# Performance work log

Hardware: AMD Instinct MI355X
Metric: run time of the kernel (lower is better)

The kernel has to match this reference:

```python
"""Hybrid parallel-branch decoder trunk: DEPTH layers plus a final RMSNorm.

Input  x: (BATCH, SEQ, D_MODEL) float32.
Output y: (BATCH, SEQ, D_MODEL).

Each layer computes h = RMSNorm(x), then one combined input projection of h whose
columns are split among three causal token mixers and the merge-gate logits:
  A: HGRN2 gated linear recurrence with state expansion and a layer-wise forget lower bound
  B: gated DeltaNet (short causal conv on q/k/v, per-head decay, chunked delta rule)
  C: sliding-window (128) grouped-query softmax attention with learned sinks and the
     shared T5 relative-position bucket bias, evaluated in banded 128-query blocks
Each branch output is multiplied by its own SiLU gate path, lifted to D_MODEL, weighted
by a per-channel sigmoid gate computed from h, summed over branches, passed through a
single output projection and added to the residual stream.
"""
import math
import jax, jax.numpy as jnp
from jax import lax
import numpy as np

D_MODEL = 1024
BATCH = 4
SEQ = 4096
DEPTH = 2

BRANCH_WIDTH = D_MODEL // 2
N_BRANCHES = 3
EPS = 1e-6

A_HEADS = 4
A_DK = BRANCH_WIDTH // A_HEADS
A_DV = BRANCH_WIDTH // A_HEADS
A_CHUNK = 64

B_HEADS = 4
B_DK = BRANCH_WIDTH // B_HEADS
B_DV = BRANCH_WIDTH // B_HEADS
B_CONV = 4
B_CONV_CH = B_HEADS * (2 * B_DK + B_DV)
B_CHUNK = 64

C_Q_HEADS = 8
C_KV_HEADS = 2
C_GROUP = C_Q_HEADS // C_KV_HEADS
C_HEAD_DIM = BRANCH_WIDTH // C_Q_HEADS
WINDOW = 128
C_BLOCK = 128
N_BUCKETS = 32
MAX_DISTANCE = 128

IN_WIDTHS = (
    A_HEADS * A_DK, A_HEADS * A_DK, A_HEADS * A_DV, A_HEADS * A_DV,
    B_CONV_CH, B_HEADS * B_DV, B_HEADS, B_HEADS,
    C_Q_HEADS * C_HEAD_DIM, C_KV_HEADS * C_HEAD_DIM,
    C_KV_HEADS * C_HEAD_DIM, C_Q_HEADS * C_HEAD_DIM,
    N_BRANCHES * D_MODEL,
)
N_IN = sum(IN_WIDTHS)


F32 = jnp.float32


def _rmsnorm(x, w):
    x32 = x.astype(F32)
    y = x32 * lax.rsqrt(jnp.mean(x32 * x32, axis=-1, keepdims=True) + EPS)
    return (y * w.astype(F32)).astype(x.dtype)


def _gated_rmsnorm(o, gate, w):
    y = o * lax.rsqrt(jnp.mean(o * o, axis=-1, keepdims=True) + EPS) * w.astype(F32)
    return y * jax.nn.silu(gate)


def _l2norm(t):
    return t * lax.rsqrt(jnp.sum(t * t, axis=-1, keepdims=True) + EPS)


def _causal_conv(x, w):
    return lax.conv_general_dilated(
        x, w[:, None, :].astype(x.dtype), window_strides=(1,), padding=[(B_CONV - 1, 0)],
        dimension_numbers=('NWC', 'WIO', 'NWC'), feature_group_count=x.shape[-1])


def _t5_bucket(dist):
    max_exact = N_BUCKETS // 2
    d_f = jnp.maximum(dist, 1).astype(F32)
    large = max_exact + (jnp.log(d_f / max_exact) / math.log(MAX_DISTANCE / max_exact)
                         * (N_BUCKETS - max_exact)).astype(jnp.int32)
    large = jnp.minimum(large, N_BUCKETS - 1)
    return jnp.where(dist < max_exact, dist, large)


def _band_dist():
    i = jnp.arange(C_BLOCK)[:, None]
    j = jnp.arange(2 * C_BLOCK)[None, :]
    return i + C_BLOCK - j


def _band_bias(rel_bias):
    bucket = _t5_bucket(jnp.maximum(_band_dist(), 0))
    bias = rel_bias.astype(F32)[bucket]
    return bias.transpose(2, 0, 1).reshape(C_KV_HEADS, C_GROUP, C_BLOCK, 2 * C_BLOCK)


def _hgrn2_branch(q, f, i, g, lb, norm_w):
    Bn, S, _ = q.shape
    n = S // A_CHUNK
    q = jax.nn.silu(q.astype(F32))
    z = f.astype(F32)
    log_f = jnp.logaddexp(jnp.log(lb), jnp.log1p(-lb) + jax.nn.log_sigmoid(z))
    k = (1.0 - lb) * jax.nn.sigmoid(-z)

    def chunks(t, d):
        return t.reshape(Bn, n, A_CHUNK, A_HEADS, d).transpose(1, 0, 3, 2, 4)

    qc, kc, gc = chunks(q, A_DK), chunks(k, A_DK), chunks(log_f, A_DK)
    vc = chunks(i.astype(F32), A_DV)
    causal = jnp.tril(jnp.ones((A_CHUNK, A_CHUNK), dtype=bool))[:, :, None]

    def step(state, inp):
        qb, kb, vb, gb = inp
        b = jnp.cumsum(gb, axis=2)
        diff = b[:, :, :, None, :] - b[:, :, None, :, :]
        decay = jnp.exp(jnp.where(causal, diff, -jnp.inf))
        scores = jnp.einsum('bhtk,bhsk,bhtsk->bhts', qb, kb, decay)
        o = (jnp.einsum('bhts,bhsv->bhtv', scores, vb)
             + jnp.einsum('bhtk,bhkv->bhtv', qb * jnp.exp(b), state))
        b_end = b[:, :, -1:, :]
        state = (state * jnp.exp(b_end[:, :, 0, :, None])
                 + jnp.einsum('bhsk,bhsv->bhkv', kb * jnp.exp(b_end - b), vb))
        return state, o

    state0 = jnp.zeros((Bn, A_HEADS, A_DK, A_DV), F32)
    _, o = lax.scan(step, state0, (qc, kc, vc, gc))
    o = o.transpose(1, 0, 3, 2, 4).reshape(Bn, S, A_HEADS, A_DV)
    gate = g.astype(F32).reshape(Bn, S, A_HEADS, A_DV)
    return _gated_rmsnorm(o, gate, norm_w).reshape(Bn, S, A_HEADS * A_DV)


def _gated_deltanet_branch(qkv, z, beta_logit, a_logit, conv_w, a_log, dt_bias, norm_w):
    Bn, S, _ = qkv.shape
    n = S // B_CHUNK
    C = B_CHUNK
    qkv = jax.nn.silu(_causal_conv(qkv, conv_w)).astype(F32)
    q, k, v = jnp.split(qkv, [B_HEADS * B_DK, 2 * B_HEADS * B_DK], axis=-1)
    q = _l2norm(q.reshape(Bn, S, B_HEADS, B_DK)) * (B_DK ** -0.5)
    k = _l2norm(k.reshape(Bn, S, B_HEADS, B_DK))
    v = v.reshape(Bn, S, B_HEADS, B_DV)
    beta = jax.nn.sigmoid(beta_logit.astype(F32))
    g = -jnp.exp(a_log.astype(F32)) * jax.nn.softplus(a_logit.astype(F32) + dt_bias.astype(F32))

    def chunks4(t):
        return t.reshape(Bn, n, C, B_HEADS, t.shape[-1]).transpose(1, 0, 3, 2, 4)

    def chunks3(t):
        return t.reshape(Bn, n, C, B_HEADS).transpose(1, 0, 3, 2)

    qc, kc, vc = chunks4(q), chunks4(k), chunks4(v)
    bc, gcum = chunks3(beta), jnp.cumsum(chunks3(g), axis=-1)
    incl = jnp.tril(jnp.ones((C, C), dtype=bool))
    strict = jnp.tril(jnp.ones((C, C), dtype=bool), k=-1)
    L = jnp.exp(jnp.where(incl, gcum[..., :, None] - gcum[..., None, :], -jnp.inf))
    kb = kc * bc[..., None]
    A = jnp.where(strict, jnp.einsum('nbhtd,nbhsd->nbhts', kb, kc) * L, 0.0)
    eye = jnp.eye(C, dtype=F32)
    T = lax.linalg.triangular_solve(eye + A, jnp.broadcast_to(eye, A.shape),
                                    left_side=True, lower=True, unit_diagonal=True)
    u = T @ (vc * bc[..., None])
    w = T @ (kb * jnp.exp(gcum)[..., None])
    qk = jnp.where(incl, jnp.einsum('nbhtd,nbhsd->nbhts', qc, kc) * L, 0.0)
    q_dec = qc * jnp.exp(gcum)[..., None]
    k_dec = kc * jnp.exp(gcum[..., -1:] - gcum)[..., None]
    g_end = jnp.exp(gcum[..., -1])

    def step(state, inp):
        qk_c, u_c, w_c, qd_c, kd_c, ge_c = inp
        v_new = u_c - jnp.einsum('bhtk,bhkv->bhtv', w_c, state)
        o = (jnp.einsum('bhtk,bhkv->bhtv', qd_c, state)
             + jnp.einsum('bhts,bhsv->bhtv', qk_c, v_new))
        state = state * ge_c[..., None, None] + jnp.einsum('bhsk,bhsv->bhkv', kd_c, v_new)
        return state, o

    state0 = jnp.zeros((Bn, B_HEADS, B_DK, B_DV), F32)
    _, o = lax.scan(step, state0, (qk, u, w, q_dec, k_dec, g_end))
    o = o.transpose(1, 0, 3, 2, 4).reshape(Bn, S, B_HEADS, B_DV)
    gate = z.astype(F32).reshape(Bn, S, B_HEADS, B_DV)
    return _gated_rmsnorm(o, gate, norm_w).reshape(Bn, S, B_HEADS * B_DV)


def _swa_sink_branch(q, k, v, g, sinks, bias_blk):
    Bn, S, _ = q.shape
    nb = S // C_BLOCK
    qb = q.astype(F32).reshape(Bn, nb, C_BLOCK, C_KV_HEADS, C_GROUP, C_HEAD_DIM)

    def band(t):
        t = t.astype(F32).reshape(Bn, S, C_KV_HEADS, C_HEAD_DIM)
        t = jnp.pad(t, ((0, 0), (C_BLOCK, 0), (0, 0), (0, 0)))
        t = t.reshape(Bn, nb + 1, C_BLOCK, C_KV_HEADS, C_HEAD_DIM)
        return jnp.concatenate([t[:, :-1], t[:, 1:]], axis=2)

    kb, vb = band(k), band(v)
    logits = jnp.einsum('bnqhgd,bnkhd->bnhgqk', qb, kb) * (C_HEAD_DIM ** -0.5) + bias_blk
    dist = _band_dist()
    key_pos = jnp.arange(nb)[:, None] * C_BLOCK + jnp.arange(2 * C_BLOCK)[None, :] - C_BLOCK
    mask = ((dist >= 0) & (dist < WINDOW))[None, :, :] & (key_pos >= 0)[:, None, :]
    logits = jnp.where(mask[None, :, None, None], logits, -jnp.inf)
    sink = jnp.broadcast_to(sinks.astype(F32).reshape(C_KV_HEADS, C_GROUP)[:, :, None, None],
                            logits.shape[:-1] + (1,))
    probs = jax.nn.softmax(jnp.concatenate([logits, sink], axis=-1), axis=-1)[..., :-1]
    o = jnp.einsum('bnhgqk,bnkhd->bnqhgd', probs, vb).reshape(Bn, S, C_Q_HEADS * C_HEAD_DIM)
    return o * jax.nn.silu(g.astype(F32))


def setup_inputs(seed: int = 0) -> dict:
    key = jax.random.key(seed)
    ks = jax.random.split(key, 15)
    nrm = jax.random.normal
    x = nrm(ks[0], (BATCH, SEQ, D_MODEL), F32)
    norm_w = 1.0 + 0.02 * nrm(ks[1], (DEPTH, D_MODEL), F32)
    w_in = nrm(ks[2], (DEPTH, D_MODEL, N_IN), F32) * (D_MODEL ** -0.5)
    conv_w = nrm(ks[3], (DEPTH, B_CONV, B_CONV_CH), F32) * (B_CONV ** -0.5)
    a_log = jnp.log(jax.random.uniform(ks[4], (DEPTH, B_HEADS), F32, 1.0, 16.0))
    dt = jnp.exp(jax.random.uniform(ks[5], (DEPTH, B_HEADS), F32, math.log(1e-3), math.log(0.1)))
    dt_bias = dt + jnp.log(-jnp.expm1(-dt))
    lb_param = 0.1 * nrm(ks[6], (DEPTH, A_HEADS * A_DK), F32)
    norm_a = 1.0 + 0.02 * nrm(ks[7], (DEPTH, A_DV), F32)
    norm_b = 1.0 + 0.02 * nrm(ks[8], (DEPTH, B_DV), F32)
    sinks = 0.5 * nrm(ks[9], (DEPTH, C_Q_HEADS), F32)
    rel_bias = 0.5 * nrm(ks[10], (N_BUCKETS, C_Q_HEADS), F32)
    w_branch = nrm(ks[11], (DEPTH, N_BRANCHES, BRANCH_WIDTH, D_MODEL), F32) * (BRANCH_WIDTH ** -0.5)
    w_out = nrm(ks[12], (DEPTH, D_MODEL, D_MODEL), F32) * (D_MODEL ** -0.5)
    final_norm = 1.0 + 0.02 * nrm(ks[13], (D_MODEL,), F32)
    return {'x': x, 'norm_w': norm_w, 'w_in': w_in, 'conv_w': conv_w, 'a_log': a_log,
            'dt_bias': dt_bias, 'lb_param': lb_param, 'norm_a': norm_a, 'norm_b': norm_b,
            'sinks': sinks, 'rel_bias': rel_bias, 'w_branch': w_branch, 'w_out': w_out,
            'final_norm': final_norm}


def reference(x, norm_w, w_in, conv_w, a_log, dt_bias, lb_param, norm_a, norm_b,
              sinks, rel_bias, w_branch, w_out, final_norm):
    Bn, S, _ = x.shape
    split_points = np.cumsum(IN_WIDTHS)[:-1].tolist()
    lb_all = jnp.cumsum(jax.nn.softmax(lb_param.astype(F32), axis=0), axis=0)
    lb_all = lb_all - lb_all[0:1]
    bias_blk = _band_bias(rel_bias)
    for l in range(DEPTH):
        h = _rmsnorm(x, norm_w[l])
        proj = h @ w_in[l]
        (a_q, a_f, a_i, a_g, b_qkv, b_z, b_beta, b_a,
         c_q, c_k, c_v, c_g, gate_logits) = jnp.split(proj, split_points, axis=-1)
        y_a = _hgrn2_branch(a_q, a_f, a_i, a_g, lb_all[l], norm_a[l])
        y_b = _gated_deltanet_branch(b_qkv, b_z, b_beta, b_a, conv_w[l], a_log[l],
                                     dt_bias[l], norm_b[l])
        y_c = _swa_sink_branch(c_q, c_k, c_v, c_g, sinks[l], bias_blk)
        ys = jnp.stack([y_a, y_b, y_c], axis=2).astype(x.dtype)
        lifted = jnp.einsum('bsnc,ncd->bsnd', ys, w_branch[l])
        gates = jax.nn.sigmoid(gate_logits.reshape(Bn, S, N_BRANCHES, D_MODEL))
        merged = jnp.sum(gates * lifted, axis=2)
        x = x + merged @ w_out[l]
    return _rmsnorm(x, final_norm)
```

## Files before the change

### kernel.hip

```cpp
#include <hip/hip_runtime.h>
#include <hip/hip_cooperative_groups.h>
#include <cstdio>
#include <cstdint>
namespace cg = cooperative_groups;

typedef unsigned short bf16_t;
typedef short bf16x8 __attribute__((ext_vector_type(8)));
typedef float f32x4 __attribute__((ext_vector_type(4)));
typedef float f32x2 __attribute__((ext_vector_type(2)));
typedef unsigned u32x4 __attribute__((ext_vector_type(4)));
typedef unsigned u32x2 __attribute__((ext_vector_type(2)));
typedef __bf16 bf16x2v __attribute__((ext_vector_type(2)));

constexpr int BATCH = 4, SEQ = 4096, M = BATCH * SEQ, D = 1024, DEPTH = 2;
constexpr int NORIG = 8456;
constexpr int NMIX = 5376;
constexpr int NGATE = 3072;
constexpr int NALL = NMIX + NGATE;
constexpr int LDP = NMIX;
constexpr int PC_AQ = 0, PC_AI = 1024, PC_AG = 1536, PC_BQKV = 2048, PC_BZ = 3584, PC_CQ = 4096, PC_CK = 4608, PC_CV = 4736, PC_CG = 4864;
constexpr float EPS = 1e-6f;
constexpr int NTHREADS = 512;
constexpr int LDS_BYTES = 155648;
#define DIAG_ZERO_C 0
#define DIAG_NAIVE_C 0
#define DIAG_DUP 0
#define DIAG_DRYMODE 1
#define DIAG_DRY 1

constexpr size_t WS_P = 0;
constexpr size_t WS_AF = WS_P + (size_t)M * LDP * 2;
constexpr size_t WS_HB = WS_AF + (size_t)M * 512 * 4;
constexpr size_t WS_WIN = WS_HB + (size_t)M * D * 2;
constexpr size_t WS_WB = WS_WIN + (size_t)NALL * D * 2;
constexpr size_t WS_WO = WS_WB + (size_t)D * 1536 * 2;
constexpr size_t WS_SM = WS_WO + (size_t)D * D * 2;
constexpr size_t WS_HALO = WS_SM + (size_t)M * 8 * 4;
constexpr size_t WS_GC = WS_HALO + (size_t)256 * 3 * 1536 * 2;
constexpr size_t WS_DEC = WS_GC + (size_t)M * 4 * 4;
constexpr size_t WS_BAR = WS_DEC + (size_t)1024 * 128 * 4;
constexpr size_t WS_QK = WS_BAR + 16384;
constexpr size_t WS_END = WS_QK + (size_t)1024 * 2560 * 2;

__device__ const unsigned char kBucket[128] = {0, 1, 2, 3, 4, 5, 6, 7, 8, 9, 10, 11, 12, 13, 14, 15, 16, 16, 16, 17, 17, 18, 18, 18, 19, 19, 19, 20, 20, 20, 20, 21, 21, 21, 21, 22, 22, 22, 22, 22, 23, 23, 23, 23, 23, 23, 24, 24, 24, 24, 24, 24, 25, 25, 25, 25, 25, 25, 25, 26, 26, 26, 26, 26, 26, 26, 26, 27, 27, 27, 27, 27, 27, 27, 27, 27, 27, 28, 28, 28, 28, 28, 28, 28, 28, 28, 28, 29, 29, 29, 29, 29, 29, 29, 29, 29, 29, 29, 29, 30, 30, 30, 30, 30, 30, 30, 30, 30, 30, 30, 30, 30, 30, 31, 31, 31, 31, 31, 31, 31, 31, 31, 31, 31, 31, 31, 31, 31};

struct Params {
    const float* x; const float* norm_w; const float* w_in; const float* conv_w; const float* a_log; const float* dt_bias;
    const float* lb_param; const float* norm_a; const float* norm_b; const float* sinks; const float* rel_bias;
    const float* w_branch; const float* w_out; const float* final_norm;
    float* out; unsigned char* ws;
};

__device__ __forceinline__ unsigned f2bf(float f) { unsigned u = __builtin_bit_cast(unsigned, f); return (u + 0x7fffu + ((u >> 16) & 1u)) >> 16; }
__device__ __forceinline__ unsigned pk2(float lo, float hi) { const f32x2 v = {lo, hi}; const bf16x2v b = __builtin_convertvector(v, bf16x2v); return __builtin_bit_cast(unsigned, b); }
__device__ __forceinline__ float bf_lo(unsigned u) { return __builtin_bit_cast(float, u << 16); }
__device__ __forceinline__ float bf_hi(unsigned u) { return __builtin_bit_cast(float, u & 0xffff0000u); }
__device__ __forceinline__ float bf2f(bf16_t b) { return __builtin_bit_cast(float, (unsigned)b << 16); }
__device__ __forceinline__ int tid_() { int t = threadIdx.x; asm volatile("" : "+v"(t)); return t; }
__device__ __forceinline__ int bid_() { int b = blockIdx.x; asm volatile("" : "+s"(b)); return b; }
__device__ __forceinline__ float dot2u(unsigned k, unsigned q, float acc) { return __builtin_amdgcn_fdot2_f32_bf16(__builtin_bit_cast(bf16x2v, k), __builtin_bit_cast(bf16x2v, q), acc, false); }
__device__ __forceinline__ float sigmoidf_(float x) { return __builtin_amdgcn_rcpf(1.0f + __expf(-x)); }
__device__ __forceinline__ float siluf_(float x) { return x * __builtin_amdgcn_rcpf(1.0f + __expf(-x)); }
template <int CTRL> __device__ __forceinline__ float dpp_mov(float x) { return __builtin_bit_cast(float, __builtin_amdgcn_mov_dpp(__builtin_bit_cast(int, x), CTRL, 0xf, 0xf, true)); }
__device__ __forceinline__ float row16_sum(float x) { x += dpp_mov<0xB1>(x); x += dpp_mov<0x4E>(x); x += dpp_mov<0x141>(x); x += dpp_mov<0x128>(x); return x; }
__device__ __forceinline__ float xor16_sum(float x) { auto s = __builtin_amdgcn_permlane16_swap(__float_as_uint(x), __float_as_uint(x), false, false); return __uint_as_float(s[0]) + __uint_as_float(s[1]); }
__device__ __forceinline__ float xor32_sum(float x) { auto s = __builtin_amdgcn_permlane32_swap(__float_as_uint(x), __float_as_uint(x), false, false); return __uint_as_float(s[0]) + __uint_as_float(s[1]); }
__device__ __forceinline__ float wave_sum(float x) { return xor32_sum(xor16_sum(row16_sum(x))); }

__device__ __forceinline__ void transpose_item(const float* W, int ldsrc, int k0, int nsrc0, bf16_t* WT, int ldd, int ndst0, int kdst0, float* scr, int lane) {
    float tv[32];
#pragma unroll
    for (int i = 0; i < 32; ++i) { const int kk = 2 * i + (lane >> 5); tv[i] = W[(size_t)(k0 + kk) * ldsrc + nsrc0 + (lane & 31)]; }
#pragma unroll
    for (int i = 0; i < 32; ++i) { const int kk = 2 * i + (lane >> 5); scr[kk * 33 + (lane & 31)] = tv[i]; }
    __builtin_amdgcn_wave_barrier();
    asm volatile("s_waitcnt lgkmcnt(0)" ::: "memory");
    const int c = lane & 7;
#pragma unroll
    for (int j = 0; j < 4; ++j) { const int n = (lane >> 3) + 8 * j; const float* s = scr + (8 * c) * 33 + n;
        u32x4 o; o.x = pk2(s[0 * 33], s[1 * 33]); o.y = pk2(s[2 * 33], s[3 * 33]); o.z = pk2(s[4 * 33], s[5 * 33]); o.w = pk2(s[6 * 33], s[7 * 33]);
        *(u32x4*)(WT + (size_t)(ndst0 + n) * ldd + kdst0 + k0 + 8 * c) = o; }
    asm volatile("s_waitcnt lgkmcnt(0)" ::: "memory");
    __builtin_amdgcn_wave_barrier();
}
__device__ __forceinline__ void phase_convert_weights(const Params& p, int l, unsigned char* lds) {
    const int tid = tid_(), lane = tid & 63, wave = tid >> 6;
    float* scr = (float*)(lds) + wave * (64 * 33);
    bf16_t* WinT = (bf16_t*)(p.ws + WS_WIN); bf16_t* WbT = (bf16_t*)(p.ws + WS_WB); bf16_t* WoT = (bf16_t*)(p.ws + WS_WO);
    const float* win = p.w_in + (size_t)l * D * NORIG; const float* wbr = p.w_branch + (size_t)l * 3 * 512 * D; const float* wo = p.w_out + (size_t)l * D * D;
    constexpr int I_IN = (D / 64) * (NALL / 32), I_B = (512 / 64) * (D / 32), I_O = (D / 64) * (D / 32);
    constexpr int NITEMS = I_IN + 3 * I_B + I_O;
    const int gw = bid_() * 8 + wave, NGW = gridDim.x * 8;
    for (int it = gw; it < NITEMS; it += NGW) {
        int r = it;
        if (r < I_IN) { const int nb = r % (NALL / 32), kb = r / (NALL / 32); const int n0 = nb * 32; const int ns = n0 < 4096 ? n0 : n0 + 8;
            transpose_item(win, NORIG, kb * 64, ns, WinT, D, n0, 0, scr, lane); continue; }
        r -= I_IN;
        if (r < 3 * I_B) { const int br = r / I_B; const int q = r % I_B; const int nb = q % (D / 32), kb = q / (D / 32);
            transpose_item(wbr + (size_t)br * 512 * D, D, kb * 64, nb * 32, WbT, 1536, nb * 32, br * 512, scr, lane); continue; }
        r -= 3 * I_B;
        { const int nb = r % (D / 32), kb = r / (D / 32); transpose_item(wo, D, kb * 64, nb * 32, WoT, D, nb * 32, 0, scr, lane); }
    }
}

template <int MODE>
__device__ __forceinline__ void phase_rowpass(const Params& p, const float* xin, const float* nw, int l, unsigned char* lds) {
    const int tid = tid_(), lane = tid & 63, wave = tid >> 6;
    float* wsm = (float*)lds;
    if (MODE == 0) {
        const float* win = p.w_in + (size_t)l * D * NORIG;
        for (int i = tid; i < 8 * D; i += NTHREADS) { const int k = i >> 3, e = i & 7; wsm[e * D + k] = win[(size_t)k * NORIG + 4096 + e]; }
        __syncthreads();
    }
    bf16_t* hb = (bf16_t*)(p.ws + WS_HB); float* sm8 = (float*)(p.ws + WS_SM);
    const int gw = bid_() * 8 + wave, NGW = gridDim.x * 8;
    f32x4 wv[4];
#pragma unroll
    for (int j = 0; j < 4; ++j) wv[j] = *(const f32x4*)(nw + 256 * j + 4 * lane);
    f32x4 wr[8][4];
    if (MODE == 0) {
#pragma unroll
        for (int e = 0; e < 8; ++e)
#pragma unroll
            for (int j = 0; j < 4; ++j) wr[e][j] = *(const f32x4*)(wsm + e * D + 256 * j + 4 * lane);
    }
    f32x4 pa[4], pb[4];
#pragma unroll
    for (int j = 0; j < 4; ++j) { pa[j] = (gw < M) ? *(const f32x4*)(xin + (size_t)gw * D + 256 * j + 4 * lane) : (f32x4){0.f, 0.f, 0.f, 0.f};
        pb[j] = (gw + NGW < M) ? *(const f32x4*)(xin + (size_t)(gw + NGW) * D + 256 * j + 4 * lane) : (f32x4){0.f, 0.f, 0.f, 0.f}; }
    for (int m = gw; m < M; m += NGW) {
        f32x4 v[4]; float s = 0.f;
#pragma unroll
        for (int j = 0; j < 4; ++j) { v[j] = pa[j]; pa[j] = pb[j]; if (m + 2 * NGW < M) pb[j] = *(const f32x4*)(xin + (size_t)(m + 2 * NGW) * D + 256 * j + 4 * lane);
            s += (v[j].x * v[j].x + v[j].y * v[j].y) + (v[j].z * v[j].z + v[j].w * v[j].w); }
        const float rstd = __builtin_amdgcn_rsqf(wave_sum(s) * (1.0f / D) + EPS);
#pragma unroll
        for (int j = 0; j < 4; ++j) v[j] = v[j] * rstd * wv[j];
        if (MODE == 1) {
            float* orow = p.out + (size_t)m * D;
#pragma unroll
            for (int j = 0; j < 4; ++j) *(f32x4*)(orow + 256 * j + 4 * lane) = v[j];
        } else {
            bf16_t* hr = hb + (size_t)m * D;
#pragma unroll
            for (int j = 0; j < 4; ++j) { u32x2 o; o.x = pk2(v[j].x, v[j].y); o.y = pk2(v[j].z, v[j].w); *(u32x2*)(hr + 256 * j + 4 * lane) = o; }
            float a[8];
#pragma unroll
            for (int e = 0; e < 8; ++e) { float t = 0.f;
#pragma unroll
                for (int j = 0; j < 4; ++j) t += (v[j].x * wr[e][j].x + v[j].y * wr[e][j].y) + (v[j].z * wr[e][j].z + v[j].w * wr[e][j].w);
                a[e] = t; }
            const bool b0 = lane & 1, b1 = lane & 2;
            const float s01 = b0 ? a[1] : a[0], o01 = b0 ? a[0] : a[1], s23 = b0 ? a[3] : a[2], o23 = b0 ? a[2] : a[3];
            const float s45 = b0 ? a[5] : a[4], o45 = b0 ? a[4] : a[5], s67 = b0 ? a[7] : a[6], o67 = b0 ? a[6] : a[7];
            const float r01 = s01 + dpp_mov<0xB1>(o01), r23 = s23 + dpp_mov<0xB1>(o23), r45 = s45 + dpp_mov<0xB1>(o45), r67 = s67 + dpp_mov<0xB1>(o67);
            const float t0 = b1 ? r23 : r01, u0 = b1 ? r01 : r23, t1 = b1 ? r67 : r45, u1 = b1 ? r45 : r67;
            float q0 = t0 + dpp_mov<0x4E>(u0);
            float q1 = t1 + dpp_mov<0x4E>(u1);
            q0 += dpp_mov<0x124>(q0); q0 += dpp_mov<0x128>(q0); q1 += dpp_mov<0x124>(q1); q1 += dpp_mov<0x128>(q1);
            q0 = xor32_sum(xor16_sum(q0)); q1 = xor32_sum(xor16_sum(q1));
            if (lane < 4) { sm8[(size_t)m * 8 + lane] = q0; sm8[(size_t)m * 8 + 4 + lane] = q1; }
        }
    }
}

namespace pg8 {
#define PG8_LAS __attribute__((address_space(3)))
constexpr int BM = 256, BK = 64, HALF = 128, HTB = HALF * BK * 2  , STAGE_BYTES = 8 * HTB, NXCD = 8, WGM = 8;

__host__ __device__ __forceinline__ int lds_byte(int r, int c) { const int st = (r >> 4) * 2 + (c >> 5), rr = r & 15, cc = c & 31, ob = rr * 64 + cc * 2; return st * 1024 + (ob ^ (((ob >> 9) & 1) << 5)); }
__host__ __device__ __forceinline__ void stage_rc(int b, int& R, int& C) { const int st = b / 1024, sb = b % 1024, swz = sb ^ (((sb >> 9) & 1) << 5); R = (st >> 1) * 16 + swz / 64; C = (st & 1) * 32 + (swz % 64) / 2; }
__host__ __device__ __forceinline__ int perm32(int rho) { const int n = rho >> 4, i = rho & 15; return 8 * (i >> 2) + 4 * n + (i & 3); }

struct Unit { int pm, pn, kb; };
struct Gemm { const bf16_t* A; const bf16_t* Bt; int lda, ldb, K; };
struct SegNone { static __device__ __forceinline__ int a(int) { return 0; } static __device__ __forceinline__ int b(int) { return 0; } };
struct StaticOrder {
    int nM, nN, nwg, G, c, nseg;
    __device__ void init(int M_, int N_, int G_, int c_, int nseg_) { nM = M_ / BM; nN = N_ / BM; nwg = nM * nN; G = G_; c = c_; nseg = nseg_; }
    __device__ bool next(int i, Unit& u) const {
        const int it = i / nseg; u.kb = i - it * nseg;
        const long L = (long)it * G + c; if (L >= nwg) return false;
        int wgid = (int)L; { const int q = nwg / NXCD, r = nwg % NXCD, xcd = wgid % NXCD, off = wgid / NXCD; wgid = (xcd < r ? xcd * (q + 1) : r * (q + 1) + (xcd - r) * q) + off; }
        const int nig = WGM * nN, gid = wgid / nig, fm = gid * WGM, gsz = (nM - fm) < WGM ? (nM - fm) : WGM;
        u.pm = fm + ((wgid % nig) % gsz); u.pn = (wgid % nig) / gsz; return true;
    }
};
__device__ __forceinline__ unsigned cvt_pk_bf16(float lo, float hi) { unsigned r; asm volatile("v_cvt_pk_bf16_f32 %0, %1, %2" : "=v"(r) : "v"(lo), "v"(hi)); return r; }
template <class Epi, class Sched, class Seg, bool ALIGN_EPI = false, bool SP2 = false>
__device__ __forceinline__ void gemm_phase(PG8_LAS unsigned char* lds, const Gemm g, const Sched& S, const Epi& E) {
    const int tid = tid_(), wid = __builtin_amdgcn_readfirstlane(tid >> 6), lane = tid & 63, wr = wid >> 2, wc = wid & 3, fr = lane & 15, fq = lane >> 4;
    const int K = g.K, nt = K / BK;
    unsigned voffA[2], voffB[2];
#pragma unroll
    for (int i = 0; i < 2; ++i) { int R, C; stage_rc(tid * 16 + i * 8192, R, C); const int Rb = Epi::PERM ? ((R & ~31) + perm32(R & 31)) : R;
        voffA[i] = (unsigned)(R * g.lda + C) * 2u; voffB[i] = (unsigned)(Rb * g.ldb + C) * 2u; }
    const size_t kstep = (size_t)(BK * 2);
    const size_t hstepA = (size_t)HALF * g.lda * 2, hstepB = (size_t)HALF * g.ldb * 2;
    const size_t tstepA = 2 * hstepA, tstepB = 2 * hstepB;
    const unsigned ldsw = (unsigned)wid * 1024u;
    const int aoff = lds_byte(wr * 64 + fr, fq * 8), boff = lds_byte(wc * 32 + fr, fq * 8);
#define PG8_SA(b, h) (((b) * 2 + (h)) * HTB)
#define PG8_SB(b, h) ((4 + (b) * 2 + (h)) * HTB)
#define PG8_STAGE(bufoff, gbase, voff) do { _Pragma("unroll") for (int _i = 0; _i < 2; ++_i) \
        __builtin_amdgcn_global_load_lds((const unsigned*)((const char*)(gbase) + (voff)[_i]), (PG8_LAS unsigned*)(lds + (bufoff) + ldsw + _i * 8192), 16, 0, 0); } while (0)
#define PG8_LDA(dst, b, h) do { _Pragma("unroll") for (int m = 0; m < 4; ++m) _Pragma("unroll") for (int k = 0; k < 2; ++k) dst[m][k] = *(const PG8_LAS bf16x8*)(lds + PG8_SA(b, h) + aoff + m * 2048 + k * 1024); } while (0)
#define PG8_LDB(dst, b, h) do { _Pragma("unroll") for (int n = 0; n < 2; ++n) _Pragma("unroll") for (int k = 0; k < 2; ++k) dst[n][k] = *(const PG8_LAS bf16x8*)(lds + PG8_SB(b, h) + boff + n * 2048 + k * 1024); } while (0)
#define PG8_MMA(ai, bj, At, Bt) do { __builtin_amdgcn_s_setprio(1); _Pragma("unroll") for (int m = 0; m < 4; ++m) _Pragma("unroll") for (int n = 0; n < 2; ++n) _Pragma("unroll") for (int k = 0; k < 2; ++k) \
        acc[ai][bj][m][n] = __builtin_amdgcn_mfma_f32_16x16x32_bf16(Bt[n][k], At[m][k], acc[ai][bj][m][n], 0, 0, 0); __builtin_amdgcn_s_setprio(0); } while (0)
#define PG8_WAIT_V(n) asm volatile("s_waitcnt vmcnt(" #n ")" ::: "memory")
#define PG8_WAIT_L(n) asm volatile("s_waitcnt lgkmcnt(" #n ")" ::: "memory")
#define PG8_BAR __builtin_amdgcn_s_barrier()
#define PG8_SCHED __builtin_amdgcn_sched_barrier(0)
    Unit cur, nxt; int ui = 0;
    if (!S.next(0, cur)) return;
    f32x4 acc[2][2][4][2];
#pragma unroll
    for (int a = 0; a < 2; ++a)
#pragma unroll
        for (int b = 0; b < 2; ++b)
#pragma unroll
            for (int m = 0; m < 4; ++m)
#pragma unroll
                for (int n = 0; n < 2; ++n) acc[a][b][m][n] = (f32x4){0.f, 0.f, 0.f, 0.f};
    bf16x8 At[4][2], B0[2][2], B1[2][2];
    const char* cA = (const char*)g.A + (size_t)cur.pm * tstepA + (size_t)Seg::a(cur.kb) * 2; const char* cB = (const char*)g.Bt + (size_t)cur.pn * tstepB + (size_t)Seg::b(cur.kb) * 2;

    if constexpr (SP2) {
        PG8_STAGE(PG8_SB(0, 0), cB, voffB); PG8_STAGE(PG8_SB(0, 1), cB + hstepB, voffB); PG8_STAGE(PG8_SA(0, 0), cA, voffA); PG8_STAGE(PG8_SA(0, 1), cA + hstepA, voffA);
        if (wr == 1) PG8_BAR;
        PG8_WAIT_V(2); PG8_BAR;
        PG8_STAGE(PG8_SB(1, 0), cB + kstep, voffB); PG8_STAGE(PG8_SA(1, 0), cA + kstep, voffA); PG8_STAGE(PG8_SB(1, 1), cB + hstepB + kstep, voffB);
        PG8_WAIT_V(6); PG8_BAR;
    } else {
        PG8_STAGE(PG8_SB(0, 0), cB, voffB); PG8_STAGE(PG8_SA(0, 0), cA, voffA); PG8_STAGE(PG8_SB(0, 1), cB + hstepB, voffB); PG8_STAGE(PG8_SA(0, 1), cA + hstepA, voffA);
        if (wr == 1) PG8_BAR;
        PG8_WAIT_V(4); PG8_BAR;
        PG8_STAGE(PG8_SB(1, 0), cB + kstep, voffB); PG8_STAGE(PG8_SA(1, 0), cA + kstep, voffA); PG8_STAGE(PG8_SB(1, 1), cB + hstepB + kstep, voffB);
        PG8_WAIT_V(6); PG8_BAR;
    }
    for (;;) {
        const bool has_next = S.next(ui + 1, nxt);
        const char* nA = has_next ? (const char*)g.A + (size_t)nxt.pm * tstepA + (size_t)Seg::a(nxt.kb) * 2 : cA; const char* nB = has_next ? (const char*)g.Bt + (size_t)nxt.pn * tstepB + (size_t)Seg::b(nxt.kb) * 2 : cB;
        for (int t = 0; t < nt; t += 2) {
            const bool last = (t == nt - 2);
            const char* a1 = cA + (size_t)(t + 1) * kstep;
            const char* a2 = last ? nA : cA + (size_t)(t + 2) * kstep; const char* b2 = last ? nB : cB + (size_t)(t + 2) * kstep;
            const char* a3 = a2 + kstep; const char* b3 = b2 + kstep;

            if constexpr (SP2) {
            PG8_LDB(B0, 0, 0); PG8_LDB(B1, 0, 1); PG8_SCHED; PG8_LDA(At, 0, 0); PG8_STAGE(PG8_SA(1, 1), a1 + hstepA, voffA);
            PG8_WAIT_V(8); PG8_WAIT_L(0); PG8_BAR; PG8_MMA(0, 0, At, B0); PG8_MMA(0, 1, At, B1); PG8_BAR; PG8_SCHED;
            PG8_LDA(At, 0, 1); PG8_STAGE(PG8_SB(0, 0), b2, voffB); PG8_STAGE(PG8_SB(0, 1), b2 + hstepB, voffB); PG8_STAGE(PG8_SA(0, 0), a2, voffA);
            PG8_WAIT_V(8); PG8_WAIT_L(0); PG8_BAR; PG8_MMA(1, 0, At, B0); PG8_MMA(1, 1, At, B1); PG8_BAR; PG8_SCHED;
            PG8_LDB(B0, 1, 0); PG8_LDB(B1, 1, 1); PG8_SCHED; PG8_LDA(At, 1, 0); PG8_STAGE(PG8_SA(0, 1), a2 + hstepA, voffA);
            PG8_WAIT_V(8); PG8_WAIT_L(0); PG8_BAR; PG8_MMA(0, 0, At, B0); PG8_MMA(0, 1, At, B1); PG8_BAR; PG8_SCHED;
            PG8_LDA(At, 1, 1); PG8_STAGE(PG8_SB(1, 0), b3, voffB); PG8_STAGE(PG8_SB(1, 1), b3 + hstepB, voffB); PG8_STAGE(PG8_SA(1, 0), a3, voffA);
            PG8_WAIT_V(8); PG8_WAIT_L(0); PG8_BAR; PG8_MMA(1, 0, At, B0); PG8_MMA(1, 1, At, B1); PG8_BAR; PG8_SCHED;
            } else {
            PG8_LDB(B0, 0, 0); PG8_SCHED; PG8_LDA(At, 0, 0); PG8_STAGE(PG8_SA(1, 1), a1 + hstepA, voffA);
            PG8_WAIT_L(8); PG8_BAR; PG8_WAIT_L(0); PG8_MMA(0, 0, At, B0); PG8_BAR; PG8_SCHED;
            PG8_LDB(B1, 0, 1); PG8_STAGE(PG8_SB(0, 0), b2, voffB);
            PG8_BAR; PG8_WAIT_L(0); PG8_MMA(0, 1, At, B1); PG8_BAR;
            PG8_LDA(At, 0, 1); PG8_STAGE(PG8_SA(0, 0), a2, voffA);
            PG8_BAR; PG8_WAIT_L(0); PG8_MMA(1, 0, At, B0); PG8_BAR; PG8_SCHED;
            PG8_STAGE(PG8_SB(0, 1), b2 + hstepB, voffB);
            PG8_WAIT_V(6); PG8_BAR; PG8_MMA(1, 1, At, B1); PG8_BAR;
            PG8_LDB(B0, 1, 0); PG8_SCHED; PG8_LDA(At, 1, 0); PG8_STAGE(PG8_SA(0, 1), a2 + hstepA, voffA);
            PG8_WAIT_L(8); PG8_BAR; PG8_WAIT_L(0); PG8_MMA(0, 0, At, B0); PG8_BAR; PG8_SCHED;
            PG8_LDB(B1, 1, 1); PG8_STAGE(PG8_SB(1, 0), b3, voffB);
            PG8_BAR; PG8_WAIT_L(0); PG8_MMA(0, 1, At, B1); PG8_BAR;
            PG8_LDA(At, 1, 1); PG8_STAGE(PG8_SA(1, 0), a3, voffA);
            PG8_BAR; PG8_WAIT_L(0); PG8_MMA(1, 0, At, B0); PG8_BAR; PG8_SCHED;
            PG8_STAGE(PG8_SB(1, 1), b3 + hstepB, voffB);
            PG8_WAIT_V(6); PG8_BAR; PG8_MMA(1, 1, At, B1); PG8_BAR;
            }
        }
        if constexpr (ALIGN_EPI) { if (wr == 0) PG8_BAR; }
        const bool keep_acc = E(acc, cur, wr, wc, fr, fq);
        if (!has_next) break;
        if (!keep_acc) {
#pragma unroll
        for (int a = 0; a < 2; ++a)
#pragma unroll
            for (int b = 0; b < 2; ++b)
#pragma unroll
                for (int m = 0; m < 4; ++m)
#pragma unroll
                    for (int n = 0; n < 2; ++n) acc[a][b][m][n] = (f32x4){0.f, 0.f, 0.f, 0.f};
        }
        cur = nxt; cA = nA; cB = nB; ++ui;
        if constexpr (ALIGN_EPI) { if (wr == 1) PG8_BAR; }
    }
    PG8_WAIT_V(0);
    if constexpr (!ALIGN_EPI) { if (wr == 0) PG8_BAR; }
    PG8_BAR;
#undef PG8_SA
#undef PG8_SB
#undef PG8_STAGE
#undef PG8_LDA
#undef PG8_LDB
#undef PG8_MMA
#undef PG8_WAIT_V
#undef PG8_WAIT_L
#undef PG8_BAR
#undef PG8_SCHED
}
}

__device__ __forceinline__ bf16_t* gate_ptr(unsigned char* ws, int br, size_t row, int d) {
    if (br == 0) return (bf16_t*)(ws + WS_P) + row * LDP + d;
    if (br == 1) return (bf16_t*)(ws + WS_P) + row * LDP + 2048 + d;
    return (bf16_t*)(ws + WS_AF) + row * 1024 + d;
}
typedef f32x4 acc_t[2][2][4][2];
struct EpiInproj {
    static constexpr bool PERM = true;
    unsigned char* ws; const float* lb_param; int l;
    __device__ __forceinline__ bool operator()(acc_t& acc, const pg8::Unit& u, int wr, int wc, int fr, int fq) const {
        bf16_t* P = (bf16_t*)(ws + WS_P); float* AF = (float*)(ws + WS_AF);
        const int row0 = u.pm * 256 + wr * 64 + fr, col0 = u.pn * 256 + wc * 32 + 8 * fq;
        const int pn = u.pn;
        if (pn == 2 || pn == 3) {
            float lb[2][8];
#pragma unroll
            for (int bj = 0; bj < 2; ++bj)
#pragma unroll
                for (int e = 0; e < 8; ++e) { float v = 0.f; if (l == 1) { const int k = col0 + bj * 128 - 512 + e; v = 1.0f / (1.0f + __expf(lb_param[k] - lb_param[512 + k])); } lb[bj][e] = v; }
#pragma unroll
            for (int ai = 0; ai < 2; ++ai)
#pragma unroll
                for (int m = 0; m < 4; ++m) { float* rowp = AF + (size_t)(row0 + ai * 128 + m * 16) * 512 + (col0 - 512);
#pragma unroll
                    for (int bj = 0; bj < 2; ++bj) { const f32x4 v0 = acc[ai][bj][m][0], v1 = acc[ai][bj][m][1]; f32x4 o0, o1;
#pragma unroll
                        for (int e = 0; e < 4; ++e) { o0[e] = lb[bj][e] + (1.0f - lb[bj][e]) * sigmoidf_(v0[e]); o1[e] = lb[bj][4 + e] + (1.0f - lb[bj][4 + e]) * sigmoidf_(v1[e]); }
                        *(f32x4*)(rowp + bj * 128) = o0; *(f32x4*)(rowp + bj * 128 + 4) = o1; } }
        } else {
            const int act = pn < 2 ? 1 : ((pn == 16 || pn == 17) ? 2 : 0);
#pragma unroll
            for (int ai = 0; ai < 2; ++ai)
#pragma unroll
                for (int m = 0; m < 4; ++m) { bf16_t* rowp = P + (size_t)(row0 + ai * 128 + m * 16) * LDP + col0;
#pragma unroll
                    for (int bj = 0; bj < 2; ++bj) { f32x4 v0 = acc[ai][bj][m][0], v1 = acc[ai][bj][m][1];
                        if (act == 1) {
#pragma unroll
                            for (int e = 0; e < 4; ++e) { v0[e] = siluf_(v0[e]); v1[e] = siluf_(v1[e]); } }
                        else if (act == 2) { v0 = v0 * 0.125f; v1 = v1 * 0.125f; }
                        u32x4 w; w.x = pk2(v0[0], v0[1]); w.y = pk2(v0[2], v0[3]); w.z = pk2(v1[0], v1[1]); w.w = pk2(v1[2], v1[3]);
                        *(u32x4*)(rowp + bj * 128) = w;
                        if (pn >= 8 && pn < 14) { const int row = row0 + ai * 128 + m * 16, tc = row & 63;
                            if (tc >= 61) *(u32x4*)((bf16_t*)(ws + WS_HALO) + ((size_t)(row >> 6) * 3 + (tc - 61)) * 1536 + (col0 + bj * 128 - PC_BQKV)) = w; } } }
        }
        return false;
    }
};
struct EpiGates {
    static constexpr bool PERM = true;
    unsigned char* ws;
    __device__ __forceinline__ bool operator()(acc_t& acc, const pg8::Unit& u, int wr, int wc, int fr, int fq) const {
        const int row0 = u.pm * 256 + wr * 64 + fr, br = u.pn >> 2, d0 = (u.pn & 3) * 256 + wc * 32 + 8 * fq;
#pragma unroll
        for (int ai = 0; ai < 2; ++ai)
#pragma unroll
            for (int m = 0; m < 4; ++m) { bf16_t* rowp = gate_ptr(ws, br, (size_t)(row0 + ai * 128 + m * 16), d0);
#pragma unroll
                for (int bj = 0; bj < 2; ++bj) { const f32x4 v0 = acc[ai][bj][m][0], v1 = acc[ai][bj][m][1];
                    u32x4 w; w.x = pk2(sigmoidf_(v0[0]), sigmoidf_(v0[1])); w.y = pk2(sigmoidf_(v0[2]), sigmoidf_(v0[3])); w.z = pk2(sigmoidf_(v1[0]), sigmoidf_(v1[1])); w.w = pk2(sigmoidf_(v1[2]), sigmoidf_(v1[3]));
                    *(u32x4*)(rowp + bj * 128) = w; } }
        return false;
    }
};
struct EpiLift {
    static constexpr bool PERM = true;
    unsigned char* ws;
    __device__ __forceinline__ bool operator()(acc_t& acc, const pg8::Unit& u, int wr, int wc, int fr, int fq) const {
        bf16_t* MG = (bf16_t*)(ws + WS_HB);
        const int row0 = u.pm * 256 + wr * 64 + fr, d0 = u.pn * 256 + wc * 32 + 8 * fq, s = u.kb;
        u32x4 ga[2][2], gb[2][2];
        auto gload = [&](int g, int slot) { const size_t row = (size_t)(row0 + (g >> 2) * 128 + (g & 3) * 16);
#pragma unroll
            for (int bj = 0; bj < 2; ++bj) { ga[slot][bj] = *(const u32x4*)gate_ptr(ws, s, row, d0 + bj * 128); if (s < 2) gb[slot][bj] = *(const u32x4*)gate_ptr(ws, s + 1, row, d0 + bj * 128); } };
        gload(0, 0);
#pragma unroll
        for (int g = 0; g < 8; ++g) { const int ai = g >> 2, m = g & 3, slot = g & 1; const size_t row = (size_t)(row0 + ai * 128 + m * 16);
            if (g + 1 < 8) gload(g + 1, slot ^ 1);
#pragma unroll
            for (int bj = 0; bj < 2; ++bj) { const u32x4 a4 = ga[slot][bj];
                f32x4 fa = (f32x4){bf_lo(a4.x), bf_hi(a4.x), bf_lo(a4.y), bf_hi(a4.y)}, fb = (f32x4){bf_lo(a4.z), bf_hi(a4.z), bf_lo(a4.w), bf_hi(a4.w)};
                if (s < 2) { const u32x4 b4 = gb[slot][bj];
                    fa[0] *= __builtin_amdgcn_rcpf(fmaxf(bf_lo(b4.x), 1e-30f)); fa[1] *= __builtin_amdgcn_rcpf(fmaxf(bf_hi(b4.x), 1e-30f));
                    fa[2] *= __builtin_amdgcn_rcpf(fmaxf(bf_lo(b4.y), 1e-30f)); fa[3] *= __builtin_amdgcn_rcpf(fmaxf(bf_hi(b4.y), 1e-30f));
                    fb[0] *= __builtin_amdgcn_rcpf(fmaxf(bf_lo(b4.z), 1e-30f)); fb[1] *= __builtin_amdgcn_rcpf(fmaxf(bf_hi(b4.z), 1e-30f));
                    fb[2] *= __builtin_amdgcn_rcpf(fmaxf(bf_lo(b4.w), 1e-30f)); fb[3] *= __builtin_amdgcn_rcpf(fmaxf(bf_hi(b4.w), 1e-30f)); }
                const f32x4 v0 = acc[ai][bj][m][0] * fa, v1 = acc[ai][bj][m][1] * fb;
                acc[ai][bj][m][0] = v0; acc[ai][bj][m][1] = v1;
                if (s == 2) { u32x4 w; w.x = pk2(v0[0], v0[1]); w.y = pk2(v0[2], v0[3]); w.z = pk2(v1[0], v1[1]); w.w = pk2(v1[2], v1[3]);
                    *(u32x4*)(MG + row * D + d0 + bj * 128) = w; }
            }
        }
        return s < 2;
    }
};
struct EpiOut {
    static constexpr bool PERM = false;
    const float* xin; float* out;
    __device__ __forceinline__ bool operator()(acc_t& acc, const pg8::Unit& u, int wr, int wc, int fr, int fq) const {
        const int row0 = u.pm * 256 + wr * 64 + fr, col0 = u.pn * 256 + wc * 32 + 4 * fq;
        f32x4 xv[2][4];
        auto gload = [&](int g, int slot) { const size_t off = (size_t)(row0 + (g >> 2) * 128 + (g & 3) * 16) * D + col0;
#pragma unroll
            for (int q = 0; q < 4; ++q) xv[slot][q] = *(const f32x4*)(xin + off + (q >> 1) * 128 + (q & 1) * 16); };
        gload(0, 0);
#pragma unroll
        for (int g = 0; g < 8; ++g) { const int ai = g >> 2, m = g & 3, slot = g & 1; const size_t off = (size_t)(row0 + ai * 128 + m * 16) * D + col0;
            if (g + 1 < 8) gload(g + 1, slot ^ 1);
#pragma unroll
            for (int q = 0; q < 4; ++q) *(f32x4*)(out + off + (q >> 1) * 128 + (q & 1) * 16) = xv[slot][q] + acc[ai][q >> 1][m][q & 1]; }
        return false;
    }
};
struct SegLift { static __device__ __forceinline__ int a(int s) { return PC_AG + (s >= 1 ? PC_BZ - PC_AG : 0) + (s >= 2 ? PC_CG - PC_BZ : 0); } static __device__ __forceinline__ int b(int s) { return s * 512; } };
__device__ __forceinline__ void phase_inproj(const Params& p, int l, unsigned char* lds) {
    pg8::Gemm g{(const bf16_t*)(p.ws + WS_HB), (const bf16_t*)(p.ws + WS_WIN), D, D, D};
    pg8::StaticOrder S; S.init(M, NMIX, (int)gridDim.x, bid_(), 1);
    EpiInproj E{p.ws, p.lb_param, l};
    pg8::gemm_phase<EpiInproj, pg8::StaticOrder, pg8::SegNone, true, true>((PG8_LAS unsigned char*)lds, g, S, E);
}
__device__ __forceinline__ void phase_gates(const Params& p, unsigned char* lds) {
    pg8::Gemm g{(const bf16_t*)(p.ws + WS_HB), (const bf16_t*)(p.ws + WS_WIN) + (size_t)NMIX * D, D, D, D};
    pg8::StaticOrder S; S.init(M, NGATE, (int)gridDim.x, bid_(), 1);
    EpiGates E{p.ws};
    pg8::gemm_phase<EpiGates, pg8::StaticOrder, pg8::SegNone, true, true>((PG8_LAS unsigned char*)lds, g, S, E);
}
__device__ __forceinline__ void phase_lift(const Params& p, unsigned char* lds) {
    pg8::Gemm g{(const bf16_t*)(p.ws + WS_P), (const bf16_t*)(p.ws + WS_WB), LDP, 1536, 512};
    pg8::StaticOrder S; S.init(M, D, (int)gridDim.x, bid_(), 3);
    EpiLift E{p.ws};
    pg8::gemm_phase<EpiLift, pg8::StaticOrder, SegLift, false, true>((PG8_LAS unsigned char*)lds, g, S, E);
}
__device__ __forceinline__ void phase_outproj(const Params& p, const float* xin, unsigned char* lds) {
    pg8::Gemm g{(const bf16_t*)(p.ws + WS_HB), (const bf16_t*)(p.ws + WS_WO), D, D, D};
    pg8::StaticOrder S; S.init(M, D, (int)gridDim.x, bid_(), 1);
    EpiOut E{xin, p.out};
    pg8::gemm_phase<EpiOut, pg8::StaticOrder, pg8::SegNone, false, true>((PG8_LAS unsigned char*)lds, g, S, E);
}

constexpr int A_TB = 16;
__device__ __forceinline__ void mixer_a(const Params& p, int bh, int vs, unsigned char* lds, int dry) {
    const int tid = tid_(), lane = tid & 63, wave = tid >> 6, r = lane >> 4, i = lane & 15;
    const int b = bh >> 2, h = bh & 3;
    bf16_t* P = (bf16_t*)(p.ws + WS_P); const float* AF = (const float*)(p.ws + WS_AF);
    constexpr int BUF = 8192 + 8192 + 2048;
    float* obuf = (float*)(lds + 2 * BUF);
    const size_t row0 = (size_t)b * SEQ;
    const int fr_row = tid >> 5, fr_c4 = (tid & 31) * 4;
    const int q_row = tid >> 5, q_c4 = (tid & 31) * 4;
    const int i_row = (tid >> 3) & 15, i_c4 = (tid & 7) * 4;
    f32x4 pf; u32x2 pq; u32x2 pi;
    auto gload = [&](int t0) {
        pf = *(const f32x4*)(AF + (row0 + t0 + fr_row) * 512 + h * 128 + fr_c4);
        pq = *(const u32x2*)(P + (row0 + t0 + q_row) * LDP + PC_AQ + h * 128 + q_c4);
        if (tid < 128) pi = *(const u32x2*)(P + (row0 + t0 + i_row) * LDP + PC_AI + h * 128 + vs * 32 + i_c4);
    };
    auto lstore = [&](int bufi) {
        float* fb = (float*)(lds + bufi * BUF); float* qb = fb + 2048; float* ib = qb + 2048;
        *(f32x4*)(fb + fr_row * 128 + fr_c4) = pf;
        *(f32x4*)(qb + q_row * 128 + q_c4) = (f32x4){bf_lo(pq.x), bf_hi(pq.x), bf_lo(pq.y), bf_hi(pq.y)};
        if (tid < 128) *(f32x4*)(ib + i_row * 32 + i_c4) = (f32x4){bf_lo(pi.x), bf_hi(pi.x), bf_lo(pi.y), bf_hi(pi.y)};
    };
    float S[8];
#pragma unroll
    for (int j = 0; j < 8; ++j) S[j] = 0.f;
    gload(0); lstore(0); __syncthreads();
    constexpr int NB = SEQ / A_TB;
    for (int bt = 0; bt < NB; ++bt) {
        const int cur = bt & 1;
        if (bt + 1 < NB) gload((bt + 1) * A_TB);
        const float* fb = (const float*)(lds + cur * BUF); const float* qb = fb + 2048; const float* ib = qb + 2048;
#pragma unroll 4
        for (int t = 0; t < A_TB; ++t) {
            const f32x4 f0 = *(const f32x4*)(fb + t * 128 + 8 * i), f1 = *(const f32x4*)(fb + t * 128 + 8 * i + 4);
            const f32x4 q0 = *(const f32x4*)(qb + t * 128 + 8 * i), q1 = *(const f32x4*)(qb + t * 128 + 8 * i + 4);
            const float iv = ib[t * 32 + wave * 4 + r];
            float pa = 0.f, pb = 0.f;
            S[0] = iv + f0[0] * (S[0] - iv); pa += q0[0] * S[0];
            S[1] = iv + f0[1] * (S[1] - iv); pb += q0[1] * S[1];
            S[2] = iv + f0[2] * (S[2] - iv); pa += q0[2] * S[2];
            S[3] = iv + f0[3] * (S[3] - iv); pb += q0[3] * S[3];
            S[4] = iv + f1[0] * (S[4] - iv); pa += q1[0] * S[4];
            S[5] = iv + f1[1] * (S[5] - iv); pb += q1[1] * S[5];
            S[6] = iv + f1[2] * (S[6] - iv); pa += q1[2] * S[6];
            S[7] = iv + f1[3] * (S[7] - iv); pb += q1[3] * S[7];
            const float o = row16_sum(pa + pb);
            if (i == 0) obuf[t * 32 + wave * 4 + r] = o;
        }
        __syncthreads();
        if (!dry) { const int t = tid >> 5, v = tid & 31; P[(row0 + bt * A_TB + t) * LDP + PC_AI + h * 128 + vs * 32 + v] = (bf16_t)f2bf(obuf[t * 32 + v]); }
        if (bt + 1 < NB) lstore(cur ^ 1);
        __syncthreads();
    }
}

constexpr int B_TB = 16;
__device__ __forceinline__ void mixer_b(const Params& p, int l, int bh, int vs, unsigned char* lds, int dry) {
    const int tid = tid_(), lane = tid & 63, wave = tid >> 6, r = lane >> 5, i = lane & 31;
    const int b = bh >> 2, h = bh & 3;
    bf16_t* P = (bf16_t*)(p.ws + WS_P); const float* sm8 = (const float*)(p.ws + WS_SM);
    const float* cw = p.conv_w + (size_t)l * 4 * 1536;
    constexpr int RAWC = 272;
    float* raw = (float*)lds;
    float* qk = (float*)(lds + 20736);
    float* vv = (float*)(lds + 20736 + 16384);
    float* sc = (float*)(lds + 20736 + 16384 + 1024);
    float* obuf = (float*)(lds + 20736 + 16384 + 1024 + 256);
    const size_t row0 = (size_t)b * SEQ;
    const float a_coef = -__expf(p.a_log[l * 4 + h]); const float dtb = p.dt_bias[l * 4 + h];
    const int cqk = tid & 255; const int chq = cqk < 128 ? h * 128 + cqk : 512 + h * 128 + (cqk - 128);
    float wq[4]; float wvv[4];
#pragma unroll
    for (int j = 0; j < 4; ++j) { wq[j] = cw[j * 1536 + chq]; wvv[j] = cw[j * 1536 + 1024 + h * 128 + vs * 16 + (tid & 15)]; }
    for (int e = tid; e < 3 * RAWC; e += NTHREADS) raw[e] = 0.f;
    float S[4] = {0.f, 0.f, 0.f, 0.f};
    u32x4 st0, st1;
    auto chunk_addr = [&](int t0, int ck) -> const bf16_t* {
        const int row = ck / 34, c8 = ck % 34; const int ch = c8 < 16 ? h * 128 + c8 * 8 : (c8 < 32 ? 512 + h * 128 + (c8 - 16) * 8 : 1024 + h * 128 + vs * 16 + (c8 - 32) * 8);
        return P + (row0 + t0 + row) * LDP + PC_BQKV + ch; };
    auto gload = [&](int t0) { st0 = *(const u32x4*)chunk_addr(t0, tid); if (tid < 32) st1 = *(const u32x4*)chunk_addr(t0, 512 + tid); };
    auto rstore = [&]() {
        { const int row = tid / 34, c8 = tid % 34; float* d = raw + (3 + row) * RAWC + c8 * 8;
          *(f32x4*)d = (f32x4){bf_lo(st0.x), bf_hi(st0.x), bf_lo(st0.y), bf_hi(st0.y)}; *(f32x4*)(d + 4) = (f32x4){bf_lo(st0.z), bf_hi(st0.z), bf_lo(st0.w), bf_hi(st0.w)}; }
        if (tid < 32) { const int ck = 512 + tid; const int row = ck / 34, c8 = ck % 34; float* d = raw + (3 + row) * RAWC + c8 * 8;
          *(f32x4*)d = (f32x4){bf_lo(st1.x), bf_hi(st1.x), bf_lo(st1.y), bf_hi(st1.y)}; *(f32x4*)(d + 4) = (f32x4){bf_lo(st1.z), bf_hi(st1.z), bf_lo(st1.w), bf_hi(st1.w)}; }
    };
    gload(0);
    constexpr int NB = SEQ / B_TB;
    for (int bt = 0; bt < NB; ++bt) {
        const int t0 = bt * B_TB;
        __syncthreads();
        rstore();
        if (bt + 1 < NB) gload(t0 + B_TB);
        __syncthreads();
        {
            const int tb = (tid >> 8) * 8;
#pragma unroll
            for (int tt = 0; tt < 8; ++tt) { const int t = tb + tt;
                const float x = raw[(t + 0) * RAWC + cqk] * wq[0] + raw[(t + 1) * RAWC + cqk] * wq[1] + raw[(t + 2) * RAWC + cqk] * wq[2] + raw[(t + 3) * RAWC + cqk] * wq[3];
                qk[t * 256 + cqk] = siluf_(x); }
            if (tid < 256) { const int t = tid >> 4, c = tid & 15;
                const float x = raw[(t + 0) * RAWC + 256 + c] * wvv[0] + raw[(t + 1) * RAWC + 256 + c] * wvv[1] + raw[(t + 2) * RAWC + 256 + c] * wvv[2] + raw[(t + 3) * RAWC + 256 + c] * wvv[3];
                vv[t * 16 + c] = siluf_(x); }
            if (tid < 16) { const f32x4 lo = *(const f32x4*)(sm8 + (row0 + t0 + tid) * 8), hi = *(const f32x4*)(sm8 + (row0 + t0 + tid) * 8 + 4);
                const float bl = lo[h], al = hi[h]; const float xx = al + dtb; const float sp = xx > 20.f ? xx : log1pf(__expf(xx));
                sc[tid * 4 + 0] = __expf(a_coef * sp); sc[tid * 4 + 1] = sigmoidf_(bl); }
        }
        __syncthreads();
        {
            const int vec = tid >> 4, sub = tid & 15; const int t = vec >> 1, which = vec & 1;
            float* src = qk + t * 256 + which * 128 + sub * 8;
            f32x4 a0 = *(f32x4*)src, a1 = *(f32x4*)(src + 4);
            float ss = (a0[0] * a0[0] + a0[1] * a0[1]) + (a0[2] * a0[2] + a0[3] * a0[3]) + (a1[0] * a1[0] + a1[1] * a1[1]) + (a1[2] * a1[2] + a1[3] * a1[3]);
            ss = row16_sum(ss);
            float sc_ = 1.0f / sqrtf(ss + EPS); if (which == 0) sc_ *= 0.08838834764831845f;
            a0 = a0 * sc_; a1 = a1 * sc_;
            *(f32x4*)src = a0; *(f32x4*)(src + 4) = a1;
        }
        __syncthreads();
        if (tid < 256) { const int t = tid >> 4, sub = tid & 15; const float* qs = qk + t * 256 + sub * 8; const float* ks = qs + 128;
            float d = 0.f;
#pragma unroll
            for (int e = 0; e < 8; ++e) d += qs[e] * ks[e];
            d = row16_sum(d); if (sub == 0) sc[t * 4 + 2] = d; }
        __syncthreads();
#pragma unroll 2
        for (int t = 0; t < B_TB; ++t) {
            const f32x4 q4 = *(const f32x4*)(qk + t * 256 + 4 * i), k4 = *(const f32x4*)(qk + t * 256 + 128 + 4 * i);
            const f32x4 s4 = *(const f32x4*)(sc + t * 4); const float vt = vv[t * 16 + wave * 2 + r];
            const float alpha = s4[0], beta = s4[1], qkd = s4[2];
            float rk = (S[0] * k4[0] + S[1] * k4[1]) + (S[2] * k4[2] + S[3] * k4[3]);
            float rq = (S[0] * q4[0] + S[1] * q4[1]) + (S[2] * q4[2] + S[3] * q4[3]);
            rk = xor16_sum(row16_sum(rk)); rq = xor16_sum(row16_sum(rq));
            const float vn = beta * (vt - alpha * rk);
            const float o = alpha * rq + qkd * vn;
            S[0] = alpha * S[0] + k4[0] * vn; S[1] = alpha * S[1] + k4[1] * vn; S[2] = alpha * S[2] + k4[2] * vn; S[3] = alpha * S[3] + k4[3] * vn;
            if (i == 0) obuf[t * 16 + wave * 2 + r] = o;
        }
        __syncthreads();
        if (tid < 256 && !dry) { const int t = tid >> 4, c = tid & 15; P[(row0 + t0 + t) * LDP + PC_BQKV + 1024 + h * 128 + vs * 16 + c] = (bf16_t)f2bf(obuf[t * 16 + c]); }
        float hv0 = 0.f, hv1 = 0.f; const int e0 = tid, e1 = tid + 512;
        if (e0 < 3 * RAWC) hv0 = raw[16 * RAWC + e0];
        if (e1 < 3 * RAWC) hv1 = raw[16 * RAWC + e1];
        __syncthreads();
        if (e0 < 3 * RAWC) raw[e0] = hv0;
        if (e1 < 3 * RAWC) raw[e1] = hv1;
    }
}


#define LDS_BARRIER() do { asm volatile("s_waitcnt lgkmcnt(0)" ::: "memory"); __builtin_amdgcn_s_barrier(); asm volatile("" ::: "memory"); } while (0)
template <int KS> __device__ __forceinline__ f32x4 mma_tile(const bf16_t* a, int lda, const bf16_t* b, int ldb, f32x4 acc, int fr, int fq) {
#pragma unroll
    for (int ks = 0; ks < KS; ++ks) {
        const bf16x8 af = *(const bf16x8*)(a + fr * lda + ks * 32 + fq * 8);
        const bf16x8 bv = *(const bf16x8*)(b + fr * ldb + ks * 32 + fq * 8);
        acc = __builtin_amdgcn_mfma_f32_16x16x32_bf16(bv, af, acc, 0, 0, 0);
    }
    return acc;
}
__device__ __forceinline__ u32x2 pack4(f32x4 v) { u32x2 o; o.x = pk2(v[0], v[1]); o.y = pk2(v[2], v[3]); return o; }
__device__ __forceinline__ f32x4 unpack4(u32x2 u) { return (f32x4){bf_lo(u.x), bf_hi(u.x), bf_lo(u.y), bf_hi(u.y)}; }

__device__ __forceinline__ void bpre_unit(const Params& p, int l, int unit, unsigned char* lds, int dry) {
    const int tid = tid_(), lane = tid & 63, wave = tid >> 6, fr = lane & 15, fq = lane >> 4;
    const int h = unit & 3, c = (unit >> 2) & 63, b = unit >> 8;
    bf16_t* P = (bf16_t*)(p.ws + WS_P); const float* sm8 = (const float*)(p.ws + WS_SM); float* GC = (float*)(p.ws + WS_GC);
    const bf16_t* HALO = (const bf16_t*)(p.ws + WS_HALO);
    const float* cw = p.conv_w + (size_t)l * 4 * 1536;
    constexpr int RP = 392;
    bf16_t* RAW = (bf16_t*)lds;
    bf16_t* KT2 = (bf16_t*)lds;
    float* TF = (float*)(lds + 18432);
    float* MS = (float*)(lds + 26880);
    bf16_t* KN = (bf16_t*)(lds + 52528);
    bf16_t* KB = (bf16_t*)(lds + 69936);
    bf16_t* XT = (bf16_t*)(lds + 87344);
    float* AM = (float*)(lds + 124208);
    bf16_t* QNS = (bf16_t*)(lds + 124208);
    bf16_t* TM = (bf16_t*)(lds + 140592);
    float* sgc = (float*)(lds + 149808); float* sbeta = sgc + 64; float* sg = sgc + 128;
    bf16_t* QKG = (bf16_t*)(p.ws + WS_QK) + (size_t)unit * 2560;
    const size_t row0 = (size_t)b * SEQ + (size_t)c * 64;
    const float a_coef = -__expf(p.a_log[l * 4 + h]); const float dtb = p.dt_bias[l * 4 + h];
    LDS_BARRIER();
#pragma unroll
    for (int i2 = 0; i2 < 6; ++i2) { const int ck = tid + 512 * i2, row = ck / 48, c8 = ck % 48;
        const int chg = c8 < 16 ? h * 128 + c8 * 8 : (c8 < 32 ? 512 + h * 128 + (c8 - 16) * 8 : 1024 + h * 128 + (c8 - 32) * 8);
        *(u32x4*)(RAW + (3 + row) * RP + c8 * 8) = *(const u32x4*)(P + (row0 + row) * LDP + PC_BQKV + chg); }
    if (tid < 144) { const int row = tid / 48, c8 = tid % 48;
        const int chg = c8 < 16 ? h * 128 + c8 * 8 : (c8 < 32 ? 512 + h * 128 + (c8 - 16) * 8 : 1024 + h * 128 + (c8 - 32) * 8);
        u32x4 v = (u32x4){0u, 0u, 0u, 0u}; if (c > 0) v = *(const u32x4*)(HALO + ((size_t)(b * 64 + c - 1) * 3 + row) * 1536 + chg);
        *(u32x4*)(RAW + row * RP + c8 * 8) = v; }
    if (tid < 64) { const float bl = sm8[(row0 + tid) * 8 + h], al = sm8[(row0 + tid) * 8 + 4 + h]; const float xx = al + dtb; const float sp = xx > 20.f ? xx : log1pf(__expf(xx));
        sg[tid] = a_coef * sp; sbeta[tid] = sigmoidf_(bl); }
    LDS_BARRIER();
    if (tid < 64) { float s0 = 0.f, s1 = 0.f;
#pragma unroll
        for (int j = 0; j < 64; j += 2) { s0 += (j <= tid) ? sg[j] : 0.f; s1 += (j + 1 <= tid) ? sg[j + 1] : 0.f; }
        const float s = s0 + s1; sgc[tid] = s; if (!dry) GC[(row0 + tid) * 4 + h] = s; }
    LDS_BARRIER();
    if (!(dry & 4)) {
    { const int sub = tid & 15, which = (tid >> 4) & 1, tb = tid >> 5; const int ch0 = which * 128 + sub * 8;
      float wq[4][8];
#pragma unroll
      for (int j = 0; j < 4; ++j)
#pragma unroll
          for (int e = 0; e < 8; ++e) wq[j][e] = cw[j * 1536 + which * 512 + h * 128 + sub * 8 + e];
#pragma unroll 1
      for (int jt = 0; jt < 4; ++jt) { const int t = tb + 16 * jt;
          float x[8] = {0.f, 0.f, 0.f, 0.f, 0.f, 0.f, 0.f, 0.f};
#pragma unroll
          for (int j = 0; j < 4; ++j) { const u32x4 r = *(const u32x4*)(RAW + (t + j) * RP + ch0);
              x[0] += bf_lo(r.x) * wq[j][0]; x[1] += bf_hi(r.x) * wq[j][1]; x[2] += bf_lo(r.y) * wq[j][2]; x[3] += bf_hi(r.y) * wq[j][3];
              x[4] += bf_lo(r.z) * wq[j][4]; x[5] += bf_hi(r.z) * wq[j][5]; x[6] += bf_lo(r.w) * wq[j][6]; x[7] += bf_hi(r.w) * wq[j][7]; }
          float ss = 0.f;
#pragma unroll
          for (int e = 0; e < 8; ++e) { x[e] = siluf_(x[e]); ss += x[e] * x[e]; }
          ss = row16_sum(ss);
          float sc_ = __builtin_amdgcn_rsqf(ss + EPS); if (which == 0) sc_ *= 0.08838834764831845f;
#pragma unroll
          for (int e = 0; e < 8; ++e) x[e] *= sc_;
          const u32x4 pk = (u32x4){pk2(x[0], x[1]), pk2(x[2], x[3]), pk2(x[4], x[5]), pk2(x[6], x[7])};
          if (which == 0) { *(u32x4*)(QNS + t * 128 + ((sub ^ (t & 15)) * 8)) = pk;
              const float eg = __expf(sgc[t]);
              const u32x4 pq = (u32x4){pk2(x[0] * eg, x[1] * eg), pk2(x[2] * eg, x[3] * eg), pk2(x[4] * eg, x[5] * eg), pk2(x[6] * eg, x[7] * eg)};
              if (!dry) *(u32x4*)(P + (row0 + t) * LDP + PC_BQKV + h * 128 + sub * 8) = pq; }
          else { *(u32x4*)(KN + t * 136 + sub * 8) = pk; const float bt = sbeta[t];
              *(u32x4*)(KB + t * 136 + sub * 8) = (u32x4){pk2(x[0] * bt, x[1] * bt), pk2(x[2] * bt, x[3] * bt), pk2(x[4] * bt, x[5] * bt), pk2(x[6] * bt, x[7] * bt)}; } } }
    { const int t = tid & 63, cg = tid >> 6; const float bt = sbeta[t];
#pragma unroll
      for (int hf = 0; hf < 2; ++hf) { const int cv = cg * 16 + hf * 8; float x[8] = {0.f, 0.f, 0.f, 0.f, 0.f, 0.f, 0.f, 0.f};
#pragma unroll
          for (int j = 0; j < 4; ++j) { const u32x4 r = *(const u32x4*)(RAW + (t + j) * RP + 256 + cv); const float* wj = cw + j * 1536 + 1024 + h * 128 + cv;
              x[0] += bf_lo(r.x) * wj[0]; x[1] += bf_hi(r.x) * wj[1]; x[2] += bf_lo(r.y) * wj[2]; x[3] += bf_hi(r.y) * wj[3];
              x[4] += bf_lo(r.z) * wj[4]; x[5] += bf_hi(r.z) * wj[5]; x[6] += bf_lo(r.w) * wj[6]; x[7] += bf_hi(r.w) * wj[7]; }
          bf16_t* xt = XT + cv * 72 + t;
#pragma unroll
          for (int e = 0; e < 8; e += 2) { const unsigned w2 = pk2(siluf_(x[e]) * bt, siluf_(x[e + 1]) * bt); xt[e * 72] = (bf16_t)(w2 & 0xffffu); xt[(e + 1) * 72] = (bf16_t)(w2 >> 16); } } }
    }
    LDS_BARRIER();
    {
      const int t = tid & 63, d0 = (tid >> 6) * 16; const float eg = __expf(sgc[t]), rg = __expf(sgc[63] - sgc[t]);
#pragma unroll
      for (int hlf = 0; hlf < 2; ++hlf) { const u32x4 kv = *(const u32x4*)(KB + t * 136 + d0 + hlf * 8); bf16_t* xt = XT + (128 + d0 + hlf * 8) * 72 + t;
          const unsigned k0 = pk2(bf_lo(kv.x) * eg, bf_hi(kv.x) * eg), k1 = pk2(bf_lo(kv.y) * eg, bf_hi(kv.y) * eg), k2 = pk2(bf_lo(kv.z) * eg, bf_hi(kv.z) * eg), k3 = pk2(bf_lo(kv.w) * eg, bf_hi(kv.w) * eg);
          xt[0 * 72] = (bf16_t)(k0 & 0xffffu); xt[1 * 72] = (bf16_t)(k0 >> 16); xt[2 * 72] = (bf16_t)(k1 & 0xffffu); xt[3 * 72] = (bf16_t)(k1 >> 16);
          xt[4 * 72] = (bf16_t)(k2 & 0xffffu); xt[5 * 72] = (bf16_t)(k2 >> 16); xt[6 * 72] = (bf16_t)(k3 & 0xffffu); xt[7 * 72] = (bf16_t)(k3 >> 16); }
#pragma unroll
      for (int hlf = 0; hlf < 2; ++hlf) { const u32x4 kv = *(const u32x4*)(KN + t * 136 + d0 + hlf * 8); bf16_t* xt = KT2 + (d0 + hlf * 8) * 72 + t;
          const unsigned k0 = pk2(bf_lo(kv.x) * rg, bf_hi(kv.x) * rg), k1 = pk2(bf_lo(kv.y) * rg, bf_hi(kv.y) * rg), k2 = pk2(bf_lo(kv.z) * rg, bf_hi(kv.z) * rg), k3 = pk2(bf_lo(kv.w) * rg, bf_hi(kv.w) * rg);
          xt[0 * 72] = (bf16_t)(k0 & 0xffffu); xt[1 * 72] = (bf16_t)(k0 >> 16); xt[2 * 72] = (bf16_t)(k1 & 0xffffu); xt[3 * 72] = (bf16_t)(k1 >> 16);
          xt[4 * 72] = (bf16_t)(k2 & 0xffffu); xt[5 * 72] = (bf16_t)(k2 >> 16); xt[6 * 72] = (bf16_t)(k3 & 0xffffu); xt[7 * 72] = (bf16_t)(k3 >> 16); } }
#pragma unroll
    for (int i2 = 0; i2 < 2; ++i2) { const int ti = 2 * wave + i2, tm = ti >> 2, tn = ti & 3;
        if (tn <= tm) { const int qrow = tm * 16 + fr; f32x4 acc = (f32x4){0.f, 0.f, 0.f, 0.f};
#pragma unroll
            for (int ks = 0; ks < 4; ++ks) acc = __builtin_amdgcn_mfma_f32_16x16x32_bf16(*(const bf16x8*)(KN + (tn * 16 + fr) * 136 + ks * 32 + fq * 8), *(const bf16x8*)(QNS + qrow * 128 + (((ks * 4 + fq) ^ (qrow & 15)) * 8)), acc, 0, 0, 0);
            const int s0 = tn * 16 + 4 * fq; const float gt = sgc[qrow]; f32x4 o;
#pragma unroll
            for (int e = 0; e < 4; ++e) o[e] = (s0 + e <= qrow) ? acc[e] * __expf(gt - sgc[s0 + e]) : 0.f;
            if (!dry) *(u32x2*)(QKG + (tm * (tm + 1) / 2 + tn) * 256 + fr * 16 + 4 * fq) = pack4(o); } }
    LDS_BARRIER();
#pragma unroll
    for (int i2 = 0; i2 < 2; ++i2) { const int ti = 2 * wave + i2, tm = ti >> 2, tn = ti & 3;
        if (tn <= tm) { f32x4 acc = mma_tile<4>(KB + tm * 16 * 136, 136, KN + tn * 16 * 136, 136, (f32x4){0.f, 0.f, 0.f, 0.f}, fr, fq);
            const int t = tm * 16 + fr, s0 = tn * 16 + 4 * fq; const float gt = sgc[t]; f32x4 o;
#pragma unroll
            for (int e = 0; e < 4; ++e) o[e] = (s0 + e < t) ? acc[e] * __expf(gt - sgc[s0 + e]) : 0.f;
            *(f32x4*)(AM + t * 64 + s0) = o; } }
    LDS_BARRIER();
    if (wave == 0 && !(dry & 2)) {
        const int off = (lane >> 5) * 32, cc = lane & 31;
        float Tc[32];
        const float* ab = AM + off * 64 + off;
        float* tf = TF + (lane >> 5) * (32 * 33) + cc;
#pragma unroll
        for (int t = 0; t < 32; ++t) { float ac4[4] = {0.f, 0.f, 0.f, 0.f};
#pragma unroll
            for (int s4 = 0; s4 < (t + 3) / 4; ++s4) { const f32x4 a = *(const f32x4*)(ab + t * 64 + 4 * s4);
#pragma unroll
                for (int e = 0; e < 4; ++e) if (4 * s4 + e < t) ac4[e] += a[e] * Tc[4 * s4 + e]; }
            int ln = cc; asm volatile("" : "+v"(ln));
            Tc[t] = ((t == ln) ? 1.f : 0.f) - ((ac4[0] + ac4[1]) + (ac4[2] + ac4[3]));
            tf[t * 33] = Tc[t];
            TM[(off + t) * 72 + off + ln] = (bf16_t)f2bf(Tc[t]);
            if (off == 0) TM[t * 72 + 32 + ln] = (bf16_t)0; }
    }
    LDS_BARRIER();
    {
      const int i = tid >> 4, j = (tid & 15) * 2; float m0 = 0.f, m1 = 0.f;
#pragma unroll
      for (int k4 = 0; k4 < 8; ++k4) { const f32x4 a = *(const f32x4*)(AM + (32 + i) * 64 + 4 * k4);
#pragma unroll
          for (int e = 0; e < 4; ++e) { const int k = 4 * k4 + e; m0 += a[e] * TF[k * 33 + j]; m1 += a[e] * TF[k * 33 + j + 1]; } }
      MS[i * 33 + j] = m0; MS[i * 33 + j + 1] = m1; }
    LDS_BARRIER();
    {
      const int i = tid >> 4, j = (tid & 15) * 2; float m0 = 0.f, m1 = 0.f;
#pragma unroll
      for (int k = 0; k < 32; ++k) { const float tk = TF[32 * 33 + i * 33 + k]; m0 += tk * MS[k * 33 + j]; m1 += tk * MS[k * 33 + j + 1]; }
      *(unsigned*)(TM + (32 + i) * 72 + j) = pk2(-m0, -m1); }
    LDS_BARRIER();
    if (!(dry & 8))
#pragma unroll
    for (int i2 = 0; i2 < 2; ++i2) { const int nt = 2 * wave + i2;
#pragma unroll
        for (int mt = 0; mt < 4; ++mt) {
            if (nt >= 8) { const f32x4 acc = mma_tile<2>(TM + mt * 16 * 72, 72, XT + nt * 16 * 72, 72, (f32x4){0.f, 0.f, 0.f, 0.f}, fr, fq);
                const int t = mt * 16 + fr, d = (nt - 8) * 16 + 4 * fq;
                if (!dry) *(u32x2*)(P + (row0 + t) * LDP + 512 + h * 128 + d) = pack4(acc); }
            else { const f32x4 acc = mma_tile<2>(XT + nt * 16 * 72, 72, TM + mt * 16 * 72, 72, (f32x4){0.f, 0.f, 0.f, 0.f}, fr, fq);
                const int v = nt * 16 + fr, t = mt * 16 + 4 * fq;
                if (!dry) *(u32x2*)(P + (row0 + (v >> 1)) * LDP + PC_BQKV + 1024 + h * 128 + (v & 1) * 64 + t) = pack4(acc); } } }
#pragma unroll
    for (int i2 = 0; i2 < 2; ++i2) { const int ck = tid + 512 * i2, k = ck >> 3, c8 = (ck & 7) * 8;
        const u32x4 v = *(const u32x4*)(KT2 + k * 72 + c8);
        if (!dry) *(u32x4*)(P + (row0 + (k >> 1)) * LDP + PC_BQKV + 512 + h * 128 + (k & 1) * 64 + c8) = v; }
}

constexpr int BS_NV = 32;
__device__ __forceinline__ void bscan_block(const Params& p, int blk, unsigned char* lds, int dry) {
    const int tid = tid_(), lane = tid & 63, wave = tid >> 6, fr = lane & 15, fq = lane >> 4;
    const int bh = blk >> 2, v0 = (blk & 3) * BS_NV, b = bh >> 2, h = bh & 3;
    const int wv = wave & 1, wt = wave >> 1;
    bf16_t* P = (bf16_t*)(p.ws + WS_P); const float* GC = (const float*)(p.ws + WS_GC); const bf16_t* QKG = (const bf16_t*)(p.ws + WS_QK);
    bf16_t* ST = (bf16_t*)lds;
    bf16_t* Wt = (bf16_t*)(lds + 8704);
    bf16_t* QD = (bf16_t*)(lds + 26112);
    bf16_t* KDT = (bf16_t*)(lds + 43520);
    bf16_t* QK = (bf16_t*)(lds + 61952);
    bf16_t* VNT = (bf16_t*)(lds + 71168);
    bf16_t* UT = (bf16_t*)(lds + 75776);
    const size_t row0 = (size_t)b * SEQ;
    f32x4 Sacc[2];
    Sacc[0] = (f32x4){0.f, 0.f, 0.f, 0.f}; Sacc[1] = (f32x4){0.f, 0.f, 0.f, 0.f};
    LDS_BARRIER();
    for (int e = tid; e < BS_NV * 136 / 2; e += NTHREADS) ((unsigned*)ST)[e] = 0u;
    for (int e = tid; e < 64 * 72 / 2; e += NTHREADS) ((unsigned*)QK)[e] = 0u;
    u32x4 rw[2], ru, rq[2], rk[2], rqk; float rge = 0.f;
    const int qk_tile = tid >> 5, qk_tm = qk_tile < 1 ? 0 : (qk_tile < 3 ? 1 : (qk_tile < 6 ? 2 : 3)), qk_tn = qk_tile - qk_tm * (qk_tm + 1) / 2;
    bf16_t* qk_dst = QK + (qk_tm * 16 + ((tid >> 1) & 15)) * 72 + qk_tn * 16 + (tid & 1) * 8;
    auto load_g1 = [&](int c) {
#pragma unroll
        for (int i2 = 0; i2 < 2; ++i2) { const int ck = tid + 512 * i2; rw[i2] = *(const u32x4*)(P + (row0 + c * 64 + (ck >> 4)) * LDP + 512 + h * 128 + (ck & 15) * 8); }
        if (tid < 256) { const int v = v0 + (tid >> 3); ru = *(const u32x4*)(P + (row0 + c * 64 + (v >> 1)) * LDP + PC_BQKV + 1024 + h * 128 + (v & 1) * 64 + (tid & 7) * 8); } };
    auto load_g2 = [&](int c) {
#pragma unroll
        for (int i2 = 0; i2 < 2; ++i2) { const int ck = tid + 512 * i2;
            rq[i2] = *(const u32x4*)(P + (row0 + c * 64 + (ck >> 4)) * LDP + PC_BQKV + h * 128 + (ck & 15) * 8);
            const int k = ck >> 3; rk[i2] = *(const u32x4*)(P + (row0 + c * 64 + (k >> 1)) * LDP + PC_BQKV + 512 + h * 128 + (k & 1) * 64 + (ck & 7) * 8); }
        if (tid < 320) rqk = *(const u32x4*)(QKG + (size_t)((b * 64 + c) * 4 + h) * 2560 + tid * 8);
        rge = GC[(row0 + c * 64 + 63) * 4 + h]; };
    auto store_g1 = [&]() {
#pragma unroll
        for (int i2 = 0; i2 < 2; ++i2) { const int ck = tid + 512 * i2; *(u32x4*)(Wt + (ck >> 4) * 136 + (ck & 15) * 8) = rw[i2]; }
        if (tid < 256) *(u32x4*)(UT + (tid >> 3) * 72 + (tid & 7) * 8) = ru; };
    float ge = 1.f;
    auto store_g2 = [&]() {
#pragma unroll
        for (int i2 = 0; i2 < 2; ++i2) { const int ck = tid + 512 * i2;
            *(u32x4*)(QD + (ck >> 4) * 136 + (ck & 15) * 8) = rq[i2]; *(u32x4*)(KDT + (ck >> 3) * 72 + (ck & 7) * 8) = rk[i2]; }
        if (tid < 320) *(u32x4*)qk_dst = rqk;
        ge = __expf(rge); };
#define LDFRAG(base, row, pitch, ks) (*(const bf16x8*)((base) + (row) * (pitch) + (ks) * 32 + fq * 8))
#define MFMA16(bfrag, afrag, acc) __builtin_amdgcn_mfma_f32_16x16x32_bf16(bfrag, afrag, acc, 0, 0, 0)
    load_g1(0); load_g2(0);
    LDS_BARRIER();
    store_g1(); load_g1(1);
    const int vrow = 16 * wv + fr;
#pragma unroll 1
    for (int c = 0; c < 64; ++c) {
        LDS_BARRIER();
        store_g2(); if (c + 1 < 64) load_g2(c + 1);
        bf16x8 sfr[4];
#pragma unroll
        for (int ks = 0; ks < 4; ++ks) sfr[ks] = LDFRAG(ST, vrow, 136, ks);
        { f32x4 acc = (f32x4){0.f, 0.f, 0.f, 0.f};
#pragma unroll
          for (int ks = 0; ks < 4; ++ks) acc = MFMA16(LDFRAG(Wt, wt * 16 + fr, 136, ks), sfr[ks], acc);
          const f32x4 u4 = unpack4(*(const u32x2*)(UT + vrow * 72 + wt * 16 + 4 * fq));
          *(u32x2*)(VNT + vrow * 72 + wt * 16 + 4 * fq) = pack4(u4 - acc); }
        LDS_BARRIER();
        if (c + 1 < 64) { store_g1(); if (c + 2 < 64) load_g1(c + 2); }
        bf16x8 vfr[2];
#pragma unroll
        for (int ks = 0; ks < 2; ++ks) vfr[ks] = LDFRAG(VNT, vrow, 72, ks);
        { f32x4 acc = (f32x4){0.f, 0.f, 0.f, 0.f};
#pragma unroll
          for (int ks = 0; ks < 4; ++ks) acc = MFMA16(sfr[ks], LDFRAG(QD, wt * 16 + fr, 136, ks), acc);
#pragma unroll
          for (int ks = 0; ks < 2; ++ks) acc = MFMA16(vfr[ks], LDFRAG(QK, wt * 16 + fr, 72, ks), acc);
          { const int t = wt * 16 + fr;
            if (!dry) *(u32x2*)(P + (row0 + c * 64 + (v0 >> 1) + (t >> 2)) * LDP + PC_BQKV + 1024 + h * 128 + (t & 3) * 32 + 16 * wv + 4 * fq) = pack4(acc); } }
#pragma unroll
        for (int i2 = 0; i2 < 2; ++i2) { const int kt = 2 * wt + i2; f32x4 acc = Sacc[i2] * ge;
#pragma unroll
            for (int ks = 0; ks < 2; ++ks) acc = MFMA16(LDFRAG(KDT, kt * 16 + fr, 72, ks), vfr[ks], acc);
            Sacc[i2] = acc;
            *(u32x2*)(ST + vrow * 136 + kt * 16 + 4 * fq) = pack4(acc); }
    }
#undef LDFRAG
#undef MFMA16
}

__device__ __forceinline__ unsigned char* a_state_row(unsigned char* ws, size_t row0, int h, int v) {
    return ws + WS_AF + (row0 + (size_t)(v >> 1)) * 2048 + (size_t)h * 512 + (size_t)(v & 1) * 256;
}
__device__ __forceinline__ void ax1_unit(const Params& p, int unit, unsigned char* lds, int dry) {
    const int tid = tid_(), lane = tid & 63, wave = tid >> 6, fr = lane & 15, fq = lane >> 4;
    const int h = unit & 3, c = (unit >> 2) & 63, b = unit >> 8;
    bf16_t* P = (bf16_t*)(p.ws + WS_P); const float* AF = (const float*)(p.ws + WS_AF); float* DEC = (float*)(p.ws + WS_DEC);
    constexpr int BP = 132;
    float* BF = (float*)lds;
    bf16_t* QM = (bf16_t*)(lds + 33792);
    bf16_t* KM = (bf16_t*)(lds + 51200);
    bf16_t* KET = (bf16_t*)(lds + 68608);
    bf16_t* VT = (bf16_t*)(lds + 87040);
    bf16_t* SC = (bf16_t*)(lds + 105472);
    const size_t row0 = (size_t)b * SEQ + (size_t)c * 64;
    const int rA = tid >> 3, cA = (tid & 7) * 16;
    const int tB = tid & 63, cB = (tid >> 6) * 16;
    LDS_BARRIER();
    f32x4 fA[4];
#pragma unroll
    for (int i = 0; i < 4; ++i) { fA[i] = *(const f32x4*)(AF + (row0 + rA) * 512 + h * 128 + cA + 4 * i);
        *(f32x4*)(BF + rA * BP + cA + 4 * i) = (f32x4){__logf(fA[i][0]), __logf(fA[i][1]), __logf(fA[i][2]), __logf(fA[i][3])}; }
    f32x4 fB[4]; u32x4 vB[2];
#pragma unroll
    for (int i = 0; i < 4; ++i) fB[i] = *(const f32x4*)(AF + (row0 + tB) * 512 + h * 128 + cB + 4 * i);
#pragma unroll
    for (int i = 0; i < 2; ++i) vB[i] = *(const u32x4*)(P + (row0 + tB) * LDP + PC_AI + h * 128 + cB + 8 * i);
    u32x4 qA[2];
#pragma unroll
    for (int i = 0; i < 2; ++i) qA[i] = *(const u32x4*)(P + (row0 + rA) * LDP + PC_AQ + h * 128 + cA + 8 * i);
    LDS_BARRIER();
    if (tid < 128) { float s = 0.f;
#pragma unroll
        for (int t = 0; t < 64; ++t) { s += BF[t * BP + tid]; BF[t * BP + tid] = s; } }
    LDS_BARRIER();
    {
      float qv[16] = {bf_lo(qA[0].x), bf_hi(qA[0].x), bf_lo(qA[0].y), bf_hi(qA[0].y), bf_lo(qA[0].z), bf_hi(qA[0].z), bf_lo(qA[0].w), bf_hi(qA[0].w),
                      bf_lo(qA[1].x), bf_hi(qA[1].x), bf_lo(qA[1].y), bf_hi(qA[1].y), bf_lo(qA[1].z), bf_hi(qA[1].z), bf_lo(qA[1].w), bf_hi(qA[1].w)};
      unsigned wm[8], wk[8], wh[8];
#pragma unroll
      for (int i = 0; i < 4; ++i) { const f32x4 bt = *(const f32x4*)(BF + rA * BP + cA + 4 * i), bm = *(const f32x4*)(BF + 31 * BP + cA + 4 * i);
          float qm[4], km[4], qh[4];
#pragma unroll
          for (int e = 0; e < 4; ++e) { const float q = qv[4 * i + e], kk = 1.0f - fA[i][e]; qm[e] = q * __expf(bt[e] - bm[e]); km[e] = kk * __expf(bm[e] - bt[e]); qh[e] = q * __expf(bt[e]); }
          wm[2 * i] = pk2(qm[0], qm[1]); wm[2 * i + 1] = pk2(qm[2], qm[3]); wk[2 * i] = pk2(km[0], km[1]); wk[2 * i + 1] = pk2(km[2], km[3]); wh[2 * i] = pk2(qh[0], qh[1]); wh[2 * i + 1] = pk2(qh[2], qh[3]); }
      *(u32x4*)(QM + rA * 136 + cA) = (u32x4){wm[0], wm[1], wm[2], wm[3]}; *(u32x4*)(QM + rA * 136 + cA + 8) = (u32x4){wm[4], wm[5], wm[6], wm[7]};
      *(u32x4*)(KM + rA * 136 + cA) = (u32x4){wk[0], wk[1], wk[2], wk[3]}; *(u32x4*)(KM + rA * 136 + cA + 8) = (u32x4){wk[4], wk[5], wk[6], wk[7]};
      bf16_t* qg = P + (row0 + rA) * LDP + PC_AQ + h * 128 + cA;
      if (!dry) { *(u32x4*)qg = (u32x4){wh[0], wh[1], wh[2], wh[3]}; *(u32x4*)(qg + 8) = (u32x4){wh[4], wh[5], wh[6], wh[7]}; } }
    {
#pragma unroll
      for (int i = 0; i < 4; ++i) { const f32x4 bt = *(const f32x4*)(BF + tB * BP + cB + 4 * i), be = *(const f32x4*)(BF + 63 * BP + cB + 4 * i);
          const unsigned w0 = pk2((1.0f - fB[i][0]) * __expf(be[0] - bt[0]), (1.0f - fB[i][1]) * __expf(be[1] - bt[1])), w1 = pk2((1.0f - fB[i][2]) * __expf(be[2] - bt[2]), (1.0f - fB[i][3]) * __expf(be[3] - bt[3]));
          bf16_t* kt = KET + (cB + 4 * i) * 72 + tB;
          kt[0] = (bf16_t)(w0 & 0xffffu); kt[72] = (bf16_t)(w0 >> 16); kt[144] = (bf16_t)(w1 & 0xffffu); kt[216] = (bf16_t)(w1 >> 16); }
#pragma unroll
      for (int i = 0; i < 2; ++i) { bf16_t* vt = VT + (cB + 8 * i) * 72 + tB;
          vt[0 * 72] = (bf16_t)(vB[i].x & 0xffffu); vt[1 * 72] = (bf16_t)(vB[i].x >> 16); vt[2 * 72] = (bf16_t)(vB[i].y & 0xffffu); vt[3 * 72] = (bf16_t)(vB[i].y >> 16);
          vt[4 * 72] = (bf16_t)(vB[i].z & 0xffffu); vt[5 * 72] = (bf16_t)(vB[i].z >> 16); vt[6 * 72] = (bf16_t)(vB[i].w & 0xffffu); vt[7 * 72] = (bf16_t)(vB[i].w >> 16); } }
    if (tid < 128 && !dry) DEC[(size_t)unit * 128 + tid] = __expf(BF[63 * BP + tid]);
    LDS_BARRIER();
#pragma unroll
    for (int i2 = 0; i2 < 2; ++i2) { const int ti = 2 * wave + i2, tm = ti >> 2, tn = ti & 3; const int t = tm * 16 + fr, s0 = tn * 16 + 4 * fq; f32x4 o = (f32x4){0.f, 0.f, 0.f, 0.f};
        if (tn <= tm) { const f32x4 acc = mma_tile<4>(QM + tm * 16 * 136, 136, KM + tn * 16 * 136, 136, (f32x4){0.f, 0.f, 0.f, 0.f}, fr, fq);
#pragma unroll
            for (int e = 0; e < 4; ++e) o[e] = (s0 + e <= t) ? acc[e] : 0.f; }
        *(u32x2*)(SC + t * 72 + s0) = pack4(o); }
    LDS_BARRIER();
    { const int vrow = 16 * wave + fr;
      bf16x8 vfr[2];
#pragma unroll
      for (int ks = 0; ks < 2; ++ks) vfr[ks] = *(const bf16x8*)(VT + vrow * 72 + ks * 32 + fq * 8);
#pragma unroll
      for (int tt = 0; tt < 4; ++tt) { f32x4 acc = (f32x4){0.f, 0.f, 0.f, 0.f};
#pragma unroll
          for (int ks = 0; ks < 2; ++ks) acc = __builtin_amdgcn_mfma_f32_16x16x32_bf16(vfr[ks], *(const bf16x8*)(SC + (tt * 16 + fr) * 72 + ks * 32 + fq * 8), acc, 0, 0, 0);
          if (!dry) *(u32x2*)(P + (row0 + tt * 16 + fr) * LDP + PC_AI + h * 128 + 16 * wave + 4 * fq) = pack4(acc); }
      unsigned char* srow = a_state_row(p.ws, row0, h, vrow);
#pragma unroll
      for (int kt = 0; kt < 8; ++kt) { f32x4 acc = (f32x4){0.f, 0.f, 0.f, 0.f};
#pragma unroll
          for (int ks = 0; ks < 2; ++ks) acc = __builtin_amdgcn_mfma_f32_16x16x32_bf16(*(const bf16x8*)(KET + (kt * 16 + fr) * 72 + ks * 32 + fq * 8), vfr[ks], acc, 0, 0, 0);
          if (!dry) *(u32x2*)(srow + (kt * 16 + 4 * fq) * 2) = pack4(acc); } }
}
__device__ __forceinline__ void ax2_scan(const Params& p, int first_block, int nblocks, int dry) {
    const int tid = tid_(); const float* DEC = (const float*)(p.ws + WS_DEC);
    for (int gid = (bid_() - first_block) * NTHREADS + tid; gid < 16 * 8192; gid += nblocks * NTHREADS) {
        const int bh = gid >> 13, e2 = gid & 8191, v = e2 >> 6, kp = (e2 & 63) * 2, b = bh >> 2, h = bh & 3;
        float s0 = 0.f, s1 = 0.f;
#pragma unroll 1
        for (int c0 = 0; c0 < 64; c0 += 8) {
            unsigned x[8]; f32x2 d[8];
#pragma unroll
            for (int j = 0; j < 8; ++j) { const int c = c0 + j; x[j] = *(const unsigned*)(a_state_row(p.ws, (size_t)b * SEQ + (size_t)c * 64, h, v) + kp * 2); d[j] = *(const f32x2*)(DEC + ((size_t)(b * 256 + c * 4 + h)) * 128 + kp); }
#pragma unroll
            for (int j = 0; j < 8; ++j) { const int c = c0 + j; if (!dry) *(unsigned*)(a_state_row(p.ws, (size_t)b * SEQ + (size_t)c * 64, h, v) + kp * 2) = pk2(s0, s1);
                s0 = d[j].x * s0 + bf_lo(x[j]); s1 = d[j].y * s1 + bf_hi(x[j]); }
        }
    }
}
__device__ __forceinline__ void ax3_unit(const Params& p, int l, int unit, unsigned char* lds, int dry) {
    const int tid = tid_(), lane = tid & 63, wave = tid >> 6, fr = lane & 15, fq = lane >> 4;
    const int h = unit & 3, c = (unit >> 2) & 63, b = unit >> 8;
    bf16_t* P = (bf16_t*)(p.ws + WS_P);
    bf16_t* QH = (bf16_t*)lds;
    bf16_t* SI = (bf16_t*)(lds + 17408);
    float* OL = (float*)(lds + 52224);
    const size_t row0 = (size_t)b * SEQ + (size_t)c * 64;
    LDS_BARRIER();
#pragma unroll
    for (int i2 = 0; i2 < 2; ++i2) { const int ck = tid + 512 * i2, row = ck >> 4, c8 = (ck & 15) * 8;
        *(u32x4*)(QH + row * 136 + c8) = *(const u32x4*)(P + (row0 + row) * LDP + PC_AQ + h * 128 + c8); }
#pragma unroll
    for (int i2 = 0; i2 < 4; ++i2) { const int ck = tid + 512 * i2, v = ck >> 4, c8 = (ck & 15) * 8;
        *(u32x4*)(SI + v * 136 + c8) = *(const u32x4*)(a_state_row(p.ws, row0, h, v) + c8 * 2); }
    LDS_BARRIER();
    { const int vrow = 16 * wave + fr;
      bf16x8 sfr[4];
#pragma unroll
      for (int ks = 0; ks < 4; ++ks) sfr[ks] = *(const bf16x8*)(SI + vrow * 136 + ks * 32 + fq * 8);
#pragma unroll
      for (int tt = 0; tt < 4; ++tt) { const int t = tt * 16 + fr;
          f32x4 acc = unpack4(*(const u32x2*)(P + (row0 + t) * LDP + PC_AI + h * 128 + 16 * wave + 4 * fq));
#pragma unroll
          for (int ks = 0; ks < 4; ++ks) acc = __builtin_amdgcn_mfma_f32_16x16x32_bf16(sfr[ks], *(const bf16x8*)(QH + t * 136 + ks * 32 + fq * 8), acc, 0, 0, 0);
          *(f32x4*)(OL + t * 132 + 16 * wave + 4 * fq) = acc; } }
    LDS_BARRIER();
    { const int t = tid >> 3, v0 = (tid & 7) * 16;
      f32x4 o[4]; float ss = 0.f;
#pragma unroll
      for (int i = 0; i < 4; ++i) { o[i] = *(const f32x4*)(OL + t * 132 + v0 + 4 * i); ss += (o[i][0] * o[i][0] + o[i][1] * o[i][1]) + (o[i][2] * o[i][2] + o[i][3] * o[i][3]); }
      ss += dpp_mov<0xB1>(ss); ss += dpp_mov<0x4E>(ss); ss += dpp_mov<0x141>(ss);
      const float rs = __builtin_amdgcn_rsqf(ss * (1.0f / 128.0f) + EPS);
      bf16_t* gp = P + (row0 + t) * LDP + PC_AG + h * 128 + v0;
      const u32x4 g0 = *(const u32x4*)gp, g1 = *(const u32x4*)(gp + 8);
      const float gt[16] = {bf_lo(g0.x), bf_hi(g0.x), bf_lo(g0.y), bf_hi(g0.y), bf_lo(g0.z), bf_hi(g0.z), bf_lo(g0.w), bf_hi(g0.w), bf_lo(g1.x), bf_hi(g1.x), bf_lo(g1.y), bf_hi(g1.y), bf_lo(g1.z), bf_hi(g1.z), bf_lo(g1.w), bf_hi(g1.w)};
      unsigned w[8];
#pragma unroll
      for (int i = 0; i < 4; ++i) { const f32x4 nw = *(const f32x4*)(p.norm_a + l * 128 + v0 + 4 * i);
          const float y0 = o[i][0] * rs * nw[0] * siluf_(gt[4 * i]), y1 = o[i][1] * rs * nw[1] * siluf_(gt[4 * i + 1]), y2 = o[i][2] * rs * nw[2] * siluf_(gt[4 * i + 2]), y3 = o[i][3] * rs * nw[3] * siluf_(gt[4 * i + 3]);
          w[2 * i] = pk2(y0, y1); w[2 * i + 1] = pk2(y2, y3); }
      if (!dry) { *(u32x4*)gp = (u32x4){w[0], w[1], w[2], w[3]}; *(u32x4*)(gp + 8) = (u32x4){w[4], w[5], w[6], w[7]}; } }
}


__device__ __forceinline__ void a2_block(const Params& p, int blk, unsigned char* lds) {
    const int tid = tid_(), lane = tid & 63, wave = tid >> 6, fr = lane & 15, fq = lane >> 4;
    const int bh = blk >> 3, v0 = (blk & 7) * 16, b = bh >> 2, h = bh & 3;
    bf16_t* P = (bf16_t*)(p.ws + WS_P); const float* DEC = (const float*)(p.ws + WS_DEC);
    const int sv = tid >> 5, sk = (tid & 31) * 4;
    f32x4 S = (f32x4){0.f, 0.f, 0.f, 0.f};
    u32x4 rq[2]; u32x2 rds; f32x4 rd;
    auto gload = [&](int c) { const size_t row0 = (size_t)b * SEQ + (size_t)c * 64;
#pragma unroll
        for (int i2 = 0; i2 < 2; ++i2) { const int ck = tid + 512 * i2; rq[i2] = *(const u32x4*)(P + (row0 + (ck >> 4)) * LDP + PC_AQ + h * 128 + (ck & 15) * 8); }
        rds = *(const u32x2*)(a_state_row(p.ws, row0, h, v0 + sv) + sk * 2);
        rd = *(const f32x4*)(DEC + (size_t)((b * 64 + c) * 4 + h) * 128 + sk); };
    gload(0);
    LDS_BARRIER();
#pragma unroll 1
    for (int c = 0; c < 64; ++c) {
        bf16_t* QH = (bf16_t*)(lds + (c & 1) * 21760); bf16_t* SI = QH + 64 * 136;
#pragma unroll
        for (int i2 = 0; i2 < 2; ++i2) { const int ck = tid + 512 * i2; *(u32x4*)(QH + (ck >> 4) * 136 + (ck & 15) * 8) = rq[i2]; }
        *(u32x2*)(SI + sv * 136 + sk) = pack4(S);
        S = S * rd + unpack4(rds);
        if (c + 1 < 64) gload(c + 1);
        LDS_BARRIER();
        if (wave < 4) { const size_t row0 = (size_t)b * SEQ + (size_t)c * 64; const int t = wave * 16 + fr;
            bf16_t* op = P + (row0 + t) * LDP + PC_AI + h * 128 + v0 + 4 * fq;
            f32x4 acc = unpack4(*(const u32x2*)op);
#pragma unroll
            for (int ks = 0; ks < 4; ++ks) acc = __builtin_amdgcn_mfma_f32_16x16x32_bf16(*(const bf16x8*)(SI + fr * 136 + ks * 32 + fq * 8), *(const bf16x8*)(QH + t * 136 + ks * 32 + fq * 8), acc, 0, 0, 0);
            *(u32x2*)op = pack4(acc); }
    }
}
__device__ __forceinline__ void cmma_unit(const Params& p, int l, int unit, unsigned char* lds, int dry) {
    const int tid = tid_(), lane = tid & 63, wave = tid >> 6, fr = lane & 15, fq = lane >> 4;
    const int kvh = unit & 1, nb = (unit >> 1) & 31, b = unit >> 6;
    bf16_t* P = (bf16_t*)(p.ws + WS_P);
    bf16_t* sK = (bf16_t*)lds;
    bf16_t* sVT = (bf16_t*)(lds + 36864);
    float* sBias = (float*)(lds + 70656);
    bf16_t* sP = (bf16_t*)(lds + 72704) + wave * (16 * 168);
    const size_t rowq0 = (size_t)b * SEQ + (size_t)nb * 128;
    const bool first = (nb == 0);
    LDS_BARRIER();
#pragma unroll
    for (int i2 = 0; i2 < 4; ++i2) { const int ck = tid + 512 * i2, j = ck >> 3, d8 = (ck & 7) * 8; u32x4 kv = (u32x4){0u, 0u, 0u, 0u};
        if (!first || j >= 128) kv = *(const u32x4*)(P + (rowq0 - 128 + j) * LDP + PC_CK + kvh * 64 + d8);
        *(u32x4*)(sK + j * 72 + d8) = kv; }
    { const int j = tid & 255, dh = (tid >> 8) * 32;
#pragma unroll
      for (int i = 0; i < 4; ++i) { u32x4 vv = (u32x4){0u, 0u, 0u, 0u};
          if (!first || j >= 128) vv = *(const u32x4*)(P + (rowq0 - 128 + j) * LDP + PC_CV + kvh * 64 + dh + 8 * i);
          bf16_t* vt = sVT + (dh + 8 * i) * 264 + j;
          vt[0 * 264] = (bf16_t)(vv.x & 0xffffu); vt[1 * 264] = (bf16_t)(vv.x >> 16); vt[2 * 264] = (bf16_t)(vv.y & 0xffffu); vt[3 * 264] = (bf16_t)(vv.y >> 16);
          vt[4 * 264] = (bf16_t)(vv.z & 0xffffu); vt[5 * 264] = (bf16_t)(vv.z >> 16); vt[6 * 264] = (bf16_t)(vv.w & 0xffffu); vt[7 * 264] = (bf16_t)(vv.w >> 16); } }
    { const int g = tid >> 7, dist = tid & 127; sBias[g * 128 + dist] = p.rel_bias[(int)kBucket[dist] * 8 + kvh * 4 + g]; }
    LDS_BARRIER();
    const int a = wave, kb0 = 32 * (a >> 1), qi = 16 * a + fr;
#pragma unroll 1
    for (int g = 0; g < 4; ++g) {
        const int hq = kvh * 4 + g; const size_t rowq = rowq0 + qi;
        bf16x8 qf[2];
#pragma unroll
        for (int ks = 0; ks < 2; ++ks) qf[ks] = *(const bf16x8*)(P + rowq * LDP + PC_CQ + hq * 64 + ks * 32 + fq * 8);
        f32x4 s[10];
#pragma unroll
        for (int kt = 0; kt < 10; ++kt) { f32x4 acc = (f32x4){0.f, 0.f, 0.f, 0.f};
#pragma unroll
            for (int ks = 0; ks < 2; ++ks) acc = __builtin_amdgcn_mfma_f32_16x16x32_bf16(*(const bf16x8*)(sK + (kb0 + kt * 16 + fr) * 72 + ks * 32 + fq * 8), qf[ks], acc, 0, 0, 0);
            s[kt] = acc; }
        const float sink = p.sinks[l * 8 + hq];
        float mx = sink;
#pragma unroll
        for (int kt = 0; kt < 10; ++kt)
#pragma unroll
            for (int e = 0; e < 4; ++e) { const int j = kb0 + kt * 16 + 4 * fq + e; const int dist = qi + 128 - j; const bool ok = (dist >= 0) && (dist < 128) && !(first && j < 128);
                const float v = ok ? s[kt][e] + sBias[g * 128 + (dist & 127)] : -1e30f; s[kt][e] = v; mx = fmaxf(mx, v); }
        { auto r16 = __builtin_amdgcn_permlane16_swap(__float_as_uint(mx), __float_as_uint(mx), false, false); mx = fmaxf(__uint_as_float(r16[0]), __uint_as_float(r16[1]));
          auto r32 = __builtin_amdgcn_permlane32_swap(__float_as_uint(mx), __float_as_uint(mx), false, false); mx = fmaxf(__uint_as_float(r32[0]), __uint_as_float(r32[1])); }
        float ls = 0.f;
#pragma unroll
        for (int kt = 0; kt < 10; ++kt) { f32x4 pe;
#pragma unroll
            for (int e = 0; e < 4; ++e) pe[e] = __expf(s[kt][e] - mx);
            const u32x2 pk = pack4(pe); ls += (bf_lo(pk.x) + bf_hi(pk.x)) + (bf_lo(pk.y) + bf_hi(pk.y));
            *(u32x2*)(sP + fr * 168 + kt * 16 + 4 * fq) = pk; }
        ls = xor32_sum(xor16_sum(ls)) + __expf(sink - mx);
        const float inv = __builtin_amdgcn_rcpf(ls);
        asm volatile("s_waitcnt lgkmcnt(0)" ::: "memory");
        bf16x8 pf[5];
#pragma unroll
        for (int ks = 0; ks < 5; ++ks) pf[ks] = *(const bf16x8*)(sP + fr * 168 + ks * 32 + fq * 8);
        bf16_t* gp = P + rowq * LDP + PC_CG + hq * 64;
#pragma unroll
        for (int dt = 0; dt < 4; ++dt) { f32x4 acc = (f32x4){0.f, 0.f, 0.f, 0.f};
#pragma unroll
            for (int ks = 0; ks < 5; ++ks) acc = __builtin_amdgcn_mfma_f32_16x16x32_bf16(*(const bf16x8*)(sVT + (dt * 16 + fr) * 264 + kb0 + ks * 32 + fq * 8), pf[ks], acc, 0, 0, 0);
            const f32x4 gt = unpack4(*(const u32x2*)(gp + dt * 16 + 4 * fq));
            f32x4 y;
#pragma unroll
            for (int e = 0; e < 4; ++e) y[e] = acc[e] * inv * siluf_(gt[e]);
            if (!dry) *(u32x2*)(gp + dt * 16 + 4 * fq) = pack4(y); }
        asm volatile("s_waitcnt lgkmcnt(0)" ::: "memory");
    }
}
__device__ __forceinline__ void mixer_c(const Params& p, int l, int unit, unsigned char* lds, int dry) {
    const int tid = tid_(), wave = tid >> 6;
    const int kvh = unit & 1, nb = (unit >> 1) & 31, b = unit >> 6;
    bf16_t* P = (bf16_t*)(p.ws + WS_P);
    bf16_t* sK = (bf16_t*)lds;
    bf16_t* sVT = (bf16_t*)(lds + 32768);
    float* sBias = (float*)(lds + 32768 + 64 * 264 * 2);
    constexpr int VTP = 264;
    const size_t rowq0 = (size_t)b * SEQ + (size_t)nb * 128;
    __syncthreads();
    for (int c = tid; c < 256 * 8; c += NTHREADS) {
        const int j = c >> 3, d8 = (c & 7) * 8; u32x4 kv = (u32x4){0u, 0u, 0u, 0u}, vv = (u32x4){0u, 0u, 0u, 0u};
        if (nb > 0 || j >= 128) { const size_t row = rowq0 - 128 + j; kv = *(const u32x4*)(P + row * LDP + PC_CK + kvh * 64 + d8); vv = *(const u32x4*)(P + row * LDP + PC_CV + kvh * 64 + d8); }
        *(u32x4*)(sK + j * 64 + d8) = kv;
        sVT[(d8 + 0) * VTP + j] = (bf16_t)(vv.x & 0xffff); sVT[(d8 + 1) * VTP + j] = (bf16_t)(vv.x >> 16);
        sVT[(d8 + 2) * VTP + j] = (bf16_t)(vv.y & 0xffff); sVT[(d8 + 3) * VTP + j] = (bf16_t)(vv.y >> 16);
        sVT[(d8 + 4) * VTP + j] = (bf16_t)(vv.z & 0xffff); sVT[(d8 + 5) * VTP + j] = (bf16_t)(vv.z >> 16);
        sVT[(d8 + 6) * VTP + j] = (bf16_t)(vv.w & 0xffff); sVT[(d8 + 7) * VTP + j] = (bf16_t)(vv.w >> 16);
    }
    { const int g = tid >> 7, dist = tid & 127; sBias[g * 128 + dist] = p.rel_bias[(int)kBucket[dist] * 8 + kvh * 4 + g]; }
    __syncthreads();
    const int g = tid >> 7, i = tid & 127, hq = kvh * 4 + g;
    const size_t rowq = rowq0 + i;
    unsigned qp[32];
#pragma unroll
    for (int c = 0; c < 8; ++c) { const u32x4 t = *(const u32x4*)(P + rowq * LDP + PC_CQ + hq * 64 + c * 8); qp[4 * c] = t.x; qp[4 * c + 1] = t.y; qp[4 * c + 2] = t.z; qp[4 * c + 3] = t.w; }
    float o[64];
#pragma unroll
    for (int d = 0; d < 64; ++d) o[d] = 0.f;
    const float sink = p.sinks[l * 8 + hq];
    float mrun = sink, lrun = 1.0f;
    const int jlo = 64 * (wave & 1);
    const bool first = (nb == 0);
    for (int jg = 0; jg < 24; ++jg) {
        const int j0 = jlo + jg * 8;
        float s[8];
#pragma unroll
        for (int u = 0; u < 8; ++u) {
            const int j = j0 + u; const bf16_t* kr = sK + j * 64; float a = 0.f;
#pragma unroll
            for (int c = 0; c < 8; ++c) { const u32x4 kk = *(const u32x4*)(kr + c * 8);
                a = dot2u(kk.x, qp[4 * c], a);
                a = dot2u(kk.y, qp[4 * c + 1], a);
                a = dot2u(kk.z, qp[4 * c + 2], a);
                a = dot2u(kk.w, qp[4 * c + 3], a); }
            const int dist = i + 128 - j; const bool ok = (dist >= 0) && (dist < 128) && !(first && j < 128);
            s[u] = ok ? a + sBias[g * 128 + (dist & 127)] : -1e30f;
        }
        float gm = fmaxf(fmaxf(fmaxf(s[0], s[1]), fmaxf(s[2], s[3])), fmaxf(fmaxf(s[4], s[5]), fmaxf(s[6], s[7])));
        const float mnew = fmaxf(mrun, gm); const float corr = __expf(mrun - mnew); mrun = mnew;
        float ps = 0.f; unsigned pp[4];
        float pe[8];
#pragma unroll
        for (int u = 0; u < 8; ++u) { pe[u] = __expf(s[u] - mnew); }
#pragma unroll
        for (int u = 0; u < 4; ++u) { pp[u] = pk2(pe[2 * u], pe[2 * u + 1]); ps += bf_lo(pp[u]) + bf_hi(pp[u]); }
        lrun = lrun * corr + ps;
#pragma unroll
        for (int d = 0; d < 64; ++d) {
            const u32x4 vt = *(const u32x4*)(sVT + d * VTP + j0);
            float a = o[d] * corr;
            a = dot2u(vt.x, pp[0], a);
            a = dot2u(vt.y, pp[1], a);
            a = dot2u(vt.z, pp[2], a);
            a = dot2u(vt.w, pp[3], a);
            o[d] = a;
        }
    }
    float inv = 1.0f / lrun;
#if DIAG_ZERO_C
    inv = 0.f;
#endif
    bf16_t* gp = P + rowq * LDP + PC_CG + hq * 64;
#pragma unroll
    for (int c = 0; c < 8; ++c) {
        const u32x4 gv = *(const u32x4*)(gp + c * 8); u32x4 ov;
        ov.x = pk2(o[8 * c + 0] * inv * siluf_(bf_lo(gv.x)), o[8 * c + 1] * inv * siluf_(bf_hi(gv.x)));
        ov.y = pk2(o[8 * c + 2] * inv * siluf_(bf_lo(gv.y)), o[8 * c + 3] * inv * siluf_(bf_hi(gv.y)));
        ov.z = pk2(o[8 * c + 4] * inv * siluf_(bf_lo(gv.z)), o[8 * c + 5] * inv * siluf_(bf_hi(gv.z)));
        ov.w = pk2(o[8 * c + 6] * inv * siluf_(bf_lo(gv.w)), o[8 * c + 7] * inv * siluf_(bf_hi(gv.w)));
        if (!dry) *(u32x4*)(gp + c * 8) = ov;
    }
}


#if DIAG_NAIVE_C
__device__ __forceinline__ void mixer_c_naive(const Params& p, int l, int unit) {
    const int tid = tid_();
    const int kvh = unit & 1, nb = (unit >> 1) & 31, b = unit >> 6;
    bf16_t* P = (bf16_t*)(p.ws + WS_P);
    const int g = tid >> 7, i = tid & 127, hq = kvh * 4 + g;
    const size_t rowq = (size_t)b * SEQ + (size_t)nb * 128 + i;
    float q[64], o[64];
#pragma unroll
    for (int d = 0; d < 64; ++d) { q[d] = bf2f(P[rowq * LDP + PC_CQ + hq * 64 + d]); o[d] = 0.f; }
    float m = p.sinks[l * 8 + hq], lsum = 1.0f;
    const int tpos = nb * 128 + i;
    for (int kp = tpos - 127; kp <= tpos; ++kp) {
        if (kp < 0) continue;
        const size_t rowk = (size_t)b * SEQ + kp;
        float s = 0.f;
#pragma unroll
        for (int d = 0; d < 64; ++d) s += q[d] * bf2f(P[rowk * LDP + PC_CK + kvh * 64 + d]);
        s += p.rel_bias[(int)kBucket[tpos - kp] * 8 + hq];
        const float mn = fmaxf(m, s); const float corr = __expf(m - mn); const float pe = __expf(s - mn); m = mn;
        lsum = lsum * corr + pe;
#pragma unroll
        for (int d = 0; d < 64; ++d) o[d] = o[d] * corr + pe * bf2f(P[rowk * LDP + PC_CV + kvh * 64 + d]);
    }
    const float inv = 1.0f / lsum;
#pragma unroll
    for (int d = 0; d < 64; ++d) { const size_t a = rowq * LDP + PC_CG + hq * 64 + d; P[a] = (bf16_t)f2bf(o[d] * inv * siluf_(bf2f(P[a]))); }
}
#endif
__device__ __forceinline__ void phase_mixers(const Params& p, int l, unsigned char* lds, int dry, int mask) {
    const int vb = bid_(), G = gridDim.x;
#pragma unroll 1
    for (int u = vb; u < 1024; u += G) { if (mask & 2) bpre_unit(p, l, u, lds, dry); if (mask & 1) ax1_unit(p, u, lds, dry); }
    if (mask & 4) {
#pragma unroll 1
    for (int u = vb; u < 256; u += G) cmma_unit(p, l, u, lds, dry); }
}
__device__ __forceinline__ void phase_scan(const Params& p, int l, unsigned char* lds, int dry, int mask) {
    const int vb = bid_();
    if (vb < 64) { if (mask & 2) bscan_block(p, vb, lds, dry); }
    else if (vb < 192) { if ((mask & 1) && !dry) a2_block(p, vb - 64, lds); }
}
__device__ __forceinline__ void phase_finalize(const Params& p, int l, int dry) {
    const int tid = tid_(), lane = tid & 63, wave = tid >> 6;
    bf16_t* P = (bf16_t*)(p.ws + WS_P);
    const int hh = lane >> 4, v8 = (lane & 15) * 8;
    float wa[8], wb[8];
#pragma unroll
    for (int e = 0; e < 8; ++e) { wa[e] = p.norm_a[l * 128 + v8 + e]; wb[e] = p.norm_b[l * 128 + v8 + e]; }
    const int gw = bid_() * 8 + wave, NGW = gridDim.x * 8;
    for (int m = gw; m < M; m += NGW) {
        bf16_t* pr = P + (size_t)m * LDP;
#pragma unroll
        for (int br = 0; br < 2; ++br) {
            const int ocol = br == 0 ? PC_AI + hh * 128 + v8 : PC_BQKV + 1024 + hh * 128 + (m & 3) * 32 + (v8 & 31);
            const int gcol = br == 0 ? PC_AG + hh * 128 + v8 : PC_BZ + hh * 128 + v8;
            const bf16_t* po = br == 0 ? pr : P + (size_t)((m & ~63) + 16 * (v8 >> 5) + ((m & 63) >> 2)) * LDP;
            const u32x4 ov = *(const u32x4*)(po + ocol); const u32x4 gv = *(const u32x4*)(pr + gcol);
            float o[8] = {bf_lo(ov.x), bf_hi(ov.x), bf_lo(ov.y), bf_hi(ov.y), bf_lo(ov.z), bf_hi(ov.z), bf_lo(ov.w), bf_hi(ov.w)};
            float gt[8] = {bf_lo(gv.x), bf_hi(gv.x), bf_lo(gv.y), bf_hi(gv.y), bf_lo(gv.z), bf_hi(gv.z), bf_lo(gv.w), bf_hi(gv.w)};
            float ss = 0.f;
#pragma unroll
            for (int e = 0; e < 8; ++e) ss += o[e] * o[e];
            ss = row16_sum(ss);
            const float rs = 1.0f / sqrtf(ss * (1.0f / 128.0f) + EPS);
            float y[8];
#pragma unroll
            for (int e = 0; e < 8; ++e) y[e] = o[e] * rs * (br == 0 ? wa[e] : wb[e]) * siluf_(gt[e]);
            u32x4 yo; yo.x = pk2(y[0], y[1]); yo.y = pk2(y[2], y[3]); yo.z = pk2(y[4], y[5]); yo.w = pk2(y[6], y[7]);
            if (!dry) *(u32x4*)(pr + gcol) = yo;
        }
    }
}

__device__ __forceinline__ int launder_i(int v) { asm volatile("" : "+s"(v)); return v; }
__device__ __forceinline__ Params launder(Params p) {
    asm volatile("" : "+s"(p.x), "+s"(p.norm_w), "+s"(p.w_in), "+s"(p.conv_w), "+s"(p.a_log), "+s"(p.dt_bias), "+s"(p.lb_param), "+s"(p.norm_a));
    asm volatile("" : "+s"(p.norm_b), "+s"(p.sinks), "+s"(p.rel_bias), "+s"(p.w_branch), "+s"(p.w_out), "+s"(p.final_norm), "+s"(p.out), "+s"(p.ws));
    return p;
}
#define XB_TMO      128
#define XB_XCNT(j)  (256  + 64 * (j))
#define XB_XSUB(j)  (1280 + 64 * (j))
#define XB_XGEN(j)  (2304 + 64 * (j))
#define XB_TOP      3328
#define XB_TOPGEN   3392
#define XCD_BAR_WORDS 3456
#define XB_SPIN_CAP (1u << 18)

__device__ __forceinline__ unsigned xb_ld(unsigned* p)              { return __hip_atomic_load(p, __ATOMIC_RELAXED, __HIP_MEMORY_SCOPE_AGENT); }
__device__ __forceinline__ unsigned xb_add(unsigned* p, unsigned v) { return __hip_atomic_fetch_add(p, v, __ATOMIC_RELAXED, __HIP_MEMORY_SCOPE_AGENT); }
__device__ __forceinline__ unsigned xb_xcc_id() { return (unsigned)__builtin_amdgcn_s_getreg((3 << 11) | 20) & 0xFu; }
#define XB_SPIN(cond, bar) do { unsigned _sp = 0; while (cond) { __builtin_amdgcn_s_sleep(1); \
    if ((++_sp & 255u) == 0u) { if (xb_ld(&(bar)[XB_TMO])) break; if (_sp > XB_SPIN_CAP) { atomicAdd(&(bar)[XB_TMO], 1u); break; } } } } while (0)

struct XcdBarrier {
    unsigned* bar; unsigned x;
    volatile __attribute__((address_space(3))) unsigned* st;
};

__device__ __forceinline__ XcdBarrier xcd_barrier_post(unsigned* bar, volatile __attribute__((address_space(3))) unsigned* st) {
    XcdBarrier b; b.bar = bar; b.x = xb_xcc_id(); b.st = st;
    if (threadIdx.x == 0) (void)xb_add(&bar[XB_XCNT(b.x)], 1u);
    return b;
}
__device__ __forceinline__ void xcd_barrier_complete(unsigned* bar, unsigned x, unsigned& nloc, unsigned& nx) {
    const unsigned G = gridDim.x * gridDim.y * gridDim.z;
    unsigned sum, cnt, mine, sp = 0u;
    for (;;) {
        sum = 0u; cnt = 0u; mine = 0u;
#pragma unroll
        for (unsigned j = 0; j < 16; ++j) { const unsigned c = xb_ld(&bar[XB_XCNT(j)]); sum += c; cnt += (c > 0u) ? 1u : 0u; mine = (j == x) ? c : mine; }
        if (sum == G) break;
        __builtin_amdgcn_s_sleep(1);
        if ((++sp & 255u) == 0u) { if (xb_ld(&bar[XB_TMO])) break; if (sp > XB_SPIN_CAP) { atomicAdd(&bar[XB_TMO], 1u); break; } }
    }
    nloc = mine > 0u ? mine : 1u; nx = cnt > 0u ? cnt : 1u;
}

__device__ __forceinline__ void xcd_barrier(const XcdBarrier& b) {
    asm volatile("s_waitcnt vmcnt(0)" ::: "memory");
    __syncthreads();
    if (threadIdx.x == 0) {
        unsigned* bar = b.bar;
        __builtin_amdgcn_s_waitcnt(0);
        unsigned nloc = b.st[0], nx = b.st[1];
        if (nloc == 0u) { xcd_barrier_complete(bar, b.x, nloc, nx); b.st[0] = nloc; b.st[1] = nx; }
        const unsigned old = xb_add(&bar[XB_XSUB(b.x)], 1u);
        const unsigned gen = old / nloc;
        if (old + 1u == (gen + 1u) * nloc) {
            __builtin_amdgcn_fence(__ATOMIC_RELEASE, "agent");
            asm volatile("s_waitcnt vmcnt(0)" ::: "memory");
            const unsigned og = xb_add(&bar[XB_TOP], 1u);
            const unsigned tg = og / nx;
            if (og + 1u == (tg + 1u) * nx) xb_add(&bar[XB_TOPGEN], 1u);
            else XB_SPIN(xb_ld(&bar[XB_TOPGEN]) == tg, bar);
            __builtin_amdgcn_fence(__ATOMIC_ACQUIRE, "agent");
            xb_add(&bar[XB_XGEN(b.x)], 1u);
            asm volatile("s_waitcnt vmcnt(0)" ::: "memory");
        } else {
            XB_SPIN(xb_ld(&bar[XB_XGEN(b.x)]) == gen, bar);
            __builtin_amdgcn_fence(__ATOMIC_ACQUIRE, "agent");
            asm volatile("s_waitcnt vmcnt(0)" ::: "memory");
        }
    }
    __syncthreads();
}


__global__ void __launch_bounds__(NTHREADS, 2) fwd_megakernel(Params p) {
    extern __shared__ __attribute__((aligned(16))) unsigned char lds[];
    cg::grid_group grid = cg::this_grid();
    volatile __attribute__((address_space(3))) unsigned* bst = (volatile __attribute__((address_space(3))) unsigned*)((__attribute__((address_space(3))) unsigned char*)lds + (LDS_BYTES - 16));
    if (threadIdx.x < 4) bst[threadIdx.x] = 0u;
    __syncthreads();
    XcdBarrier xbar = xcd_barrier_post((unsigned*)(p.ws + WS_BAR), bst);
#define GRID_BAR() xcd_barrier(xbar)
#pragma unroll 1
    for (int l0 = 0; l0 < DEPTH; ++l0) {
        { const Params q = launder(p); const int l = launder_i(l0); phase_convert_weights(q, l, lds); }
        __syncthreads();
        { const Params q = launder(p); const int l = launder_i(l0); phase_rowpass<0>(q, (l == 0) ? q.x : q.out, q.norm_w + (size_t)l * D, l, lds); }
        if (l0 == 0) grid.sync(); else GRID_BAR();
#if DIAG_DUP == 1
        { const Params q = launder(p); const int l = launder_i(l0); phase_convert_weights(q, l, lds); }
        __syncthreads();
        { const Params q = launder(p); const int l = launder_i(l0); phase_rowpass<0>(q, (l == 0) ? q.x : q.out, q.norm_w + (size_t)l * D, l, lds); }
        GRID_BAR();
#endif
#if DIAG_DUP == 7
        { const Params q = launder(p); const int l = launder_i(l0); phase_convert_weights(q, l, lds); }
        GRID_BAR();
#endif
#if DIAG_DUP == 8
        { const Params q = launder(p); const int l = launder_i(l0); phase_rowpass<0>(q, (l == 0) ? q.x : q.out, q.norm_w + (size_t)l * D, l, lds); }
        GRID_BAR();
#endif
#if DIAG_DUP == 2
        { const Params q = launder(p); const int l = launder_i(l0); phase_inproj(q, l, lds); }
        GRID_BAR();
#endif
        { const Params q = launder(p); const int l = launder_i(l0); phase_inproj(q, l, lds); }
        GRID_BAR();
#if DIAG_DUP >= 10 && DIAG_DUP < 20
        { const Params q = launder(p); const int l = launder_i(l0); phase_mixers(q, l, lds, launder_i(DIAG_DRYMODE), launder_i(DIAG_DUP - 10)); }
        GRID_BAR();
#endif
        { const Params q = launder(p); const int l = launder_i(l0); phase_mixers(q, l, lds, launder_i(0), launder_i(7)); }
        GRID_BAR();
#if DIAG_DUP >= 20 && DIAG_DUP < 30
        { const Params q = launder(p); const int l = launder_i(l0); phase_scan(q, l, lds, launder_i(1), launder_i(DIAG_DUP - 20)); }
        GRID_BAR();
#endif
        { const Params q = launder(p); const int l = launder_i(l0); phase_scan(q, l, lds, launder_i(0), launder_i(3)); }
        GRID_BAR();
#if DIAG_DUP == 9
        { const Params q = launder(p); const int l = launder_i(l0); phase_finalize(q, l, launder_i(1)); }
        GRID_BAR();
#endif
        { const Params q = launder(p); const int l = launder_i(l0); phase_finalize(q, l, launder_i(0)); }
#if DIAG_DUP == 4
        { const Params q = launder(p); phase_gates(q, lds); }
        GRID_BAR();
#endif
        { const Params q = launder(p); phase_gates(q, lds); }
        GRID_BAR();
#if DIAG_DUP == 5
        { const Params q = launder(p); phase_lift(q, lds); }
        GRID_BAR();
#endif
        { const Params q = launder(p); phase_lift(q, lds); }
        GRID_BAR();
#if DIAG_DUP == 30
        if (l0 == 0) { { const Params q = launder(p); phase_outproj(q, q.x, lds); } GRID_BAR(); }
#endif
        { const Params q = launder(p); const int l = launder_i(l0); phase_outproj(q, (l == 0) ? q.x : q.out, lds); }
        GRID_BAR();
#if DIAG_DUP == 6
        GRID_BAR(); GRID_BAR(); GRID_BAR(); GRID_BAR(); GRID_BAR(); GRID_BAR(); GRID_BAR(); GRID_BAR(); GRID_BAR(); GRID_BAR();
#endif
    }
    { const Params q = launder(p); phase_rowpass<1>(q, q.out, q.final_norm, 0, lds); }
}

extern "C" void kernel_launch(void* const* d_in, const int* in_sizes, int n_in, void* d_out, int out_size, void* d_ws, size_t ws_size, hipStream_t stream) {
    static int grid_blocks = 0;
    if (grid_blocks == 0) {
        if (n_in != 14 || in_sizes[0] != M * D || out_size != M * D || ws_size < WS_END) {
            fprintf(stderr, "kernel_launch: unexpected shapes n_in=%d in0=%d out=%d ws=%zu (need %zu)\n", n_in, n_in > 0 ? in_sizes[0] : -1, out_size, ws_size, (size_t)WS_END); grid_blocks = -1; return; }
        int dev = 0, cus = 0, per_cu = 0;
        hipGetDevice(&dev);
        hipDeviceGetAttribute(&cus, hipDeviceAttributeMultiprocessorCount, dev);
        hipFuncSetAttribute((const void*)fwd_megakernel, hipFuncAttributeMaxDynamicSharedMemorySize, LDS_BYTES);
        hipOccupancyMaxActiveBlocksPerMultiprocessor(&per_cu, (const void*)fwd_megakernel, NTHREADS, LDS_BYTES);
        if (per_cu < 1) { fprintf(stderr, "kernel_launch: occupancy query says %d blocks/CU\n", per_cu); per_cu = 1; }
        if (per_cu > 1) per_cu = 1;
        grid_blocks = cus * per_cu;
        if (grid_blocks < 256) { fprintf(stderr, "kernel_launch: needs >= 256 resident blocks, got %d\n", grid_blocks); grid_blocks = -1; return; }
    }
    if (grid_blocks < 0) return;
    Params p{};
    p.x = (const float*)d_in[0]; p.norm_w = (const float*)d_in[1]; p.w_in = (const float*)d_in[2]; p.conv_w = (const float*)d_in[3];
    p.a_log = (const float*)d_in[4]; p.dt_bias = (const float*)d_in[5]; p.lb_param = (const float*)d_in[6]; p.norm_a = (const float*)d_in[7];
    p.norm_b = (const float*)d_in[8]; p.sinks = (const float*)d_in[9]; p.rel_bias = (const float*)d_in[10]; p.w_branch = (const float*)d_in[11];
    p.w_out = (const float*)d_in[12]; p.final_norm = (const float*)d_in[13];
    p.out = (float*)d_out; p.ws = (unsigned char*)d_ws;
    (void)hipMemsetAsync((char*)d_ws + WS_BAR, 0, 16384, stream);
    void* args[] = {&p};
    hipError_t e = hipLaunchCooperativeKernel((const void*)fwd_megakernel, dim3(grid_blocks), dim3(NTHREADS), args, LDS_BYTES, stream);
    if (e != hipSuccess) fprintf(stderr, "cooperative launch failed: %s (grid %d)\n", hipGetErrorString(e), grid_blocks);
}
```

Measured before the change: 1.520 ms.

## Reschedule mixer phases: defer one inproj tile, move attention into scan, prefetch units

The in-projection GEMM now skips one N-tile column (tile 7). That column is computed later during the scan phase by blocks that finish the HGRN2 second pass. The sliding-window attention (cmma) units move out of the mixer phase into the scan phase, where otherwise idle blocks 192-255 run them. The DeltaNet preprocessing and ax1 units now prefetch the next unit's global data into registers while the current unit computes. Diagnostic duplicate-phase code and the unused scalar mixers are removed. The risks are a correctness dependency on which columns tile 7 covers, since later phases must not read them early, and added register pressure from the prefetch buffers.

```diff
diff --git a/kernel.hip b/kernel.hip
--- a/kernel.hip
+++ b/kernel.hip
@@ -22,11 +22,6 @@
 constexpr float EPS = 1e-6f;
 constexpr int NTHREADS = 512;
 constexpr int LDS_BYTES = 155648;
-#define DIAG_ZERO_C 0
-#define DIAG_NAIVE_C 0
-#define DIAG_DUP 0
-#define DIAG_DRYMODE 1
-#define DIAG_DRY 1
 
 constexpr size_t WS_P = 0;
 constexpr size_t WS_AF = WS_P + (size_t)M * LDP * 2;
@@ -176,16 +171,18 @@
 struct Gemm { const bf16_t* A; const bf16_t* Bt; int lda, ldb, K; };
 struct SegNone { static __device__ __forceinline__ int a(int) { return 0; } static __device__ __forceinline__ int b(int) { return 0; } };
 struct StaticOrder {
-    int nM, nN, nwg, G, c, nseg;
-    __device__ void init(int M_, int N_, int G_, int c_, int nseg_) { nM = M_ / BM; nN = N_ / BM; nwg = nM * nN; G = G_; c = c_; nseg = nseg_; }
+    int nM, nN, nwg, G, c, nseg, skip;
+    __device__ void init(int M_, int N_, int G_, int c_, int nseg_, int skip_ = -1) { nM = M_ / BM; nN = N_ / BM - (skip_ >= 0 ? 1 : 0); nwg = nM * nN; G = G_; c = c_; nseg = nseg_; skip = skip_; }
     __device__ bool next(int i, Unit& u) const {
         const int it = i / nseg; u.kb = i - it * nseg;
         const long L = (long)it * G + c; if (L >= nwg) return false;
         int wgid = (int)L; { const int q = nwg / NXCD, r = nwg % NXCD, xcd = wgid % NXCD, off = wgid / NXCD; wgid = (xcd < r ? xcd * (q + 1) : r * (q + 1) + (xcd - r) * q) + off; }
         const int nig = WGM * nN, gid = wgid / nig, fm = gid * WGM, gsz = (nM - fm) < WGM ? (nM - fm) : WGM;
-        u.pm = fm + ((wgid % nig) % gsz); u.pn = (wgid % nig) / gsz; return true;
+        u.pm = fm + ((wgid % nig) % gsz); u.pn = (wgid % nig) / gsz; if (skip >= 0 && u.pn >= skip) ++u.pn; return true;
     }
 };
+struct OneTile { int pm, pn; bool on;
+    __device__ bool next(int i, Unit& u) const { if (i != 0 || !on) return false; u.pm = pm; u.pn = pn; u.kb = 0; return true; } };
 __device__ __forceinline__ unsigned cvt_pk_bf16(float lo, float hi) { unsigned r; asm volatile("v_cvt_pk_bf16_f32 %0, %1, %2" : "=v"(r) : "v"(lo), "v"(hi)); return r; }
 template <class Epi, class Sched, class Seg, bool ALIGN_EPI = false, bool SP2 = false>
 __device__ __forceinline__ void gemm_phase(PG8_LAS unsigned char* lds, const Gemm g, const Sched& S, const Epi& E) {
@@ -421,12 +418,19 @@
         return false;
     }
 };
+constexpr int INPROJ_LATE_TILE = 7;
 struct SegLift { static __device__ __forceinline__ int a(int s) { return PC_AG + (s >= 1 ? PC_BZ - PC_AG : 0) + (s >= 2 ? PC_CG - PC_BZ : 0); } static __device__ __forceinline__ int b(int s) { return s * 512; } };
 __device__ __forceinline__ void phase_inproj(const Params& p, int l, unsigned char* lds) {
     pg8::Gemm g{(const bf16_t*)(p.ws + WS_HB), (const bf16_t*)(p.ws + WS_WIN), D, D, D};
-    pg8::StaticOrder S; S.init(M, NMIX, (int)gridDim.x, bid_(), 1);
+    pg8::StaticOrder S; S.init(M, NMIX, (int)gridDim.x, bid_(), 1, INPROJ_LATE_TILE);
     EpiInproj E{p.ws, p.lb_param, l};
     pg8::gemm_phase<EpiInproj, pg8::StaticOrder, pg8::SegNone, true, true>((PG8_LAS unsigned char*)lds, g, S, E);
+}
+__device__ __forceinline__ void inproj_late_tile(const Params& p, int l, int pm, unsigned char* lds) {
+    pg8::Gemm g{(const bf16_t*)(p.ws + WS_HB), (const bf16_t*)(p.ws + WS_WIN), D, D, D};
+    pg8::OneTile S{pm, INPROJ_LATE_TILE, true};
+    EpiInproj E{p.ws, p.lb_param, l};
+    pg8::gemm_phase<EpiInproj, pg8::OneTile, pg8::SegNone, false, true>((PG8_LAS unsigned char*)lds, g, S, E);
 }
 __device__ __forceinline__ void phase_gates(const Params& p, unsigned char* lds) {
     pg8::Gemm g{(const bf16_t*)(p.ws + WS_HB), (const bf16_t*)(p.ws + WS_WIN) + (size_t)NMIX * D, D, D, D};
@@ -447,157 +451,6 @@
     pg8::gemm_phase<EpiOut, pg8::StaticOrder, pg8::SegNone, false, true>((PG8_LAS unsigned char*)lds, g, S, E);
 }
 
-constexpr int A_TB = 16;
-__device__ __forceinline__ void mixer_a(const Params& p, int bh, int vs, unsigned char* lds, int dry) {
-    const int tid = tid_(), lane = tid & 63, wave = tid >> 6, r = lane >> 4, i = lane & 15;
-    const int b = bh >> 2, h = bh & 3;
-    bf16_t* P = (bf16_t*)(p.ws + WS_P); const float* AF = (const float*)(p.ws + WS_AF);
-    constexpr int BUF = 8192 + 8192 + 2048;
-    float* obuf = (float*)(lds + 2 * BUF);
-    const size_t row0 = (size_t)b * SEQ;
-    const int fr_row = tid >> 5, fr_c4 = (tid & 31) * 4;
-    const int q_row = tid >> 5, q_c4 = (tid & 31) * 4;
-    const int i_row = (tid >> 3) & 15, i_c4 = (tid & 7) * 4;
-    f32x4 pf; u32x2 pq; u32x2 pi;
-    auto gload = [&](int t0) {
-        pf = *(const f32x4*)(AF + (row0 + t0 + fr_row) * 512 + h * 128 + fr_c4);
-        pq = *(const u32x2*)(P + (row0 + t0 + q_row) * LDP + PC_AQ + h * 128 + q_c4);
-        if (tid < 128) pi = *(const u32x2*)(P + (row0 + t0 + i_row) * LDP + PC_AI + h * 128 + vs * 32 + i_c4);
-    };
-    auto lstore = [&](int bufi) {
-        float* fb = (float*)(lds + bufi * BUF); float* qb = fb + 2048; float* ib = qb + 2048;
-        *(f32x4*)(fb + fr_row * 128 + fr_c4) = pf;
-        *(f32x4*)(qb + q_row * 128 + q_c4) = (f32x4){bf_lo(pq.x), bf_hi(pq.x), bf_lo(pq.y), bf_hi(pq.y)};
-        if (tid < 128) *(f32x4*)(ib + i_row * 32 + i_c4) = (f32x4){bf_lo(pi.x), bf_hi(pi.x), bf_lo(pi.y), bf_hi(pi.y)};
-    };
-    float S[8];
-#pragma unroll
-    for (int j = 0; j < 8; ++j) S[j] = 0.f;
-    gload(0); lstore(0); __syncthreads();
-    constexpr int NB = SEQ / A_TB;
-    for (int bt = 0; bt < NB; ++bt) {
-        const int cur = bt & 1;
-        if (bt + 1 < NB) gload((bt + 1) * A_TB);
-        const float* fb = (const float*)(lds + cur * BUF); const float* qb = fb + 2048; const float* ib = qb + 2048;
-#pragma unroll 4
-        for (int t = 0; t < A_TB; ++t) {
-            const f32x4 f0 = *(const f32x4*)(fb + t * 128 + 8 * i), f1 = *(const f32x4*)(fb + t * 128 + 8 * i + 4);
-            const f32x4 q0 = *(const f32x4*)(qb + t * 128 + 8 * i), q1 = *(const f32x4*)(qb + t * 128 + 8 * i + 4);
-            const float iv = ib[t * 32 + wave * 4 + r];
-            float pa = 0.f, pb = 0.f;
-            S[0] = iv + f0[0] * (S[0] - iv); pa += q0[0] * S[0];
-            S[1] = iv + f0[1] * (S[1] - iv); pb += q0[1] * S[1];
-            S[2] = iv + f0[2] * (S[2] - iv); pa += q0[2] * S[2];
-            S[3] = iv + f0[3] * (S[3] - iv); pb += q0[3] * S[3];
-            S[4] = iv + f1[0] * (S[4] - iv); pa += q1[0] * S[4];
-            S[5] = iv + f1[1] * (S[5] - iv); pb += q1[1] * S[5];
-            S[6] = iv + f1[2] * (S[6] - iv); pa += q1[2] * S[6];
-            S[7] = iv + f1[3] * (S[7] - iv); pb += q1[3] * S[7];
-            const float o = row16_sum(pa + pb);
-            if (i == 0) obuf[t * 32 + wave * 4 + r] = o;
-        }
-        __syncthreads();
-        if (!dry) { const int t = tid >> 5, v = tid & 31; P[(row0 + bt * A_TB + t) * LDP + PC_AI + h * 128 + vs * 32 + v] = (bf16_t)f2bf(obuf[t * 32 + v]); }
-        if (bt + 1 < NB) lstore(cur ^ 1);
-        __syncthreads();
-    }
-}
-
-constexpr int B_TB = 16;
-__device__ __forceinline__ void mixer_b(const Params& p, int l, int bh, int vs, unsigned char* lds, int dry) {
-    const int tid = tid_(), lane = tid & 63, wave = tid >> 6, r = lane >> 5, i = lane & 31;
-    const int b = bh >> 2, h = bh & 3;
-    bf16_t* P = (bf16_t*)(p.ws + WS_P); const float* sm8 = (const float*)(p.ws + WS_SM);
-    const float* cw = p.conv_w + (size_t)l * 4 * 1536;
-    constexpr int RAWC = 272;
-    float* raw = (float*)lds;
-    float* qk = (float*)(lds + 20736);
-    float* vv = (float*)(lds + 20736 + 16384);
-    float* sc = (float*)(lds + 20736 + 16384 + 1024);
-    float* obuf = (float*)(lds + 20736 + 16384 + 1024 + 256);
-    const size_t row0 = (size_t)b * SEQ;
-    const float a_coef = -__expf(p.a_log[l * 4 + h]); const float dtb = p.dt_bias[l * 4 + h];
-    const int cqk = tid & 255; const int chq = cqk < 128 ? h * 128 + cqk : 512 + h * 128 + (cqk - 128);
-    float wq[4]; float wvv[4];
-#pragma unroll
-    for (int j = 0; j < 4; ++j) { wq[j] = cw[j * 1536 + chq]; wvv[j] = cw[j * 1536 + 1024 + h * 128 + vs * 16 + (tid & 15)]; }
-    for (int e = tid; e < 3 * RAWC; e += NTHREADS) raw[e] = 0.f;
-    float S[4] = {0.f, 0.f, 0.f, 0.f};
-    u32x4 st0, st1;
-    auto chunk_addr = [&](int t0, int ck) -> const bf16_t* {
-        const int row = ck / 34, c8 = ck % 34; const int ch = c8 < 16 ? h * 128 + c8 * 8 : (c8 < 32 ? 512 + h * 128 + (c8 - 16) * 8 : 1024 + h * 128 + vs * 16 + (c8 - 32) * 8);
-        return P + (row0 + t0 + row) * LDP + PC_BQKV + ch; };
-    auto gload = [&](int t0) { st0 = *(const u32x4*)chunk_addr(t0, tid); if (tid < 32) st1 = *(const u32x4*)chunk_addr(t0, 512 + tid); };
-    auto rstore = [&]() {
-        { const int row = tid / 34, c8 = tid % 34; float* d = raw + (3 + row) * RAWC + c8 * 8;
-          *(f32x4*)d = (f32x4){bf_lo(st0.x), bf_hi(st0.x), bf_lo(st0.y), bf_hi(st0.y)}; *(f32x4*)(d + 4) = (f32x4){bf_lo(st0.z), bf_hi(st0.z), bf_lo(st0.w), bf_hi(st0.w)}; }
-        if (tid < 32) { const int ck = 512 + tid; const int row = ck / 34, c8 = ck % 34; float* d = raw + (3 + row) * RAWC + c8 * 8;
-          *(f32x4*)d = (f32x4){bf_lo(st1.x), bf_hi(st1.x), bf_lo(st1.y), bf_hi(st1.y)}; *(f32x4*)(d + 4) = (f32x4){bf_lo(st1.z), bf_hi(st1.z), bf_lo(st1.w), bf_hi(st1.w)}; }
-    };
-    gload(0);
-    constexpr int NB = SEQ / B_TB;
-    for (int bt = 0; bt < NB; ++bt) {
-        const int t0 = bt * B_TB;
-        __syncthreads();
-        rstore();
-        if (bt + 1 < NB) gload(t0 + B_TB);
-        __syncthreads();
-        {
-            const int tb = (tid >> 8) * 8;
-#pragma unroll
-            for (int tt = 0; tt < 8; ++tt) { const int t = tb + tt;
-                const float x = raw[(t + 0) * RAWC + cqk] * wq[0] + raw[(t + 1) * RAWC + cqk] * wq[1] + raw[(t + 2) * RAWC + cqk] * wq[2] + raw[(t + 3) * RAWC + cqk] * wq[3];
-                qk[t * 256 + cqk] = siluf_(x); }
-            if (tid < 256) { const int t = tid >> 4, c = tid & 15;
-                const float x = raw[(t + 0) * RAWC + 256 + c] * wvv[0] + raw[(t + 1) * RAWC + 256 + c] * wvv[1] + raw[(t + 2) * RAWC + 256 + c] * wvv[2] + raw[(t + 3) * RAWC + 256 + c] * wvv[3];
-                vv[t * 16 + c] = siluf_(x); }
-            if (tid < 16) { const f32x4 lo = *(const f32x4*)(sm8 + (row0 + t0 + tid) * 8), hi = *(const f32x4*)(sm8 + (row0 + t0 + tid) * 8 + 4);
-                const float bl = lo[h], al = hi[h]; const float xx = al + dtb; const float sp = xx > 20.f ? xx : log1pf(__expf(xx));
-                sc[tid * 4 + 0] = __expf(a_coef * sp); sc[tid * 4 + 1] = sigmoidf_(bl); }
-        }
-        __syncthreads();
-        {
-            const int vec = tid >> 4, sub = tid & 15; const int t = vec >> 1, which = vec & 1;
-            float* src = qk + t * 256 + which * 128 + sub * 8;
-            f32x4 a0 = *(f32x4*)src, a1 = *(f32x4*)(src + 4);
-            float ss = (a0[0] * a0[0] + a0[1] * a0[1]) + (a0[2] * a0[2] + a0[3] * a0[3]) + (a1[0] * a1[0] + a1[1] * a1[1]) + (a1[2] * a1[2] + a1[3] * a1[3]);
-            ss = row16_sum(ss);
-            float sc_ = 1.0f / sqrtf(ss + EPS); if (which == 0) sc_ *= 0.08838834764831845f;
-            a0 = a0 * sc_; a1 = a1 * sc_;
-            *(f32x4*)src = a0; *(f32x4*)(src + 4) = a1;
-        }
-        __syncthreads();
-        if (tid < 256) { const int t = tid >> 4, sub = tid & 15; const float* qs = qk + t * 256 + sub * 8; const float* ks = qs + 128;
-            float d = 0.f;
-#pragma unroll
-            for (int e = 0; e < 8; ++e) d += qs[e] * ks[e];
-            d = row16_sum(d); if (sub == 0) sc[t * 4 + 2] = d; }
-        __syncthreads();
-#pragma unroll 2
-        for (int t = 0; t < B_TB; ++t) {
-            const f32x4 q4 = *(const f32x4*)(qk + t * 256 + 4 * i), k4 = *(const f32x4*)(qk + t * 256 + 128 + 4 * i);
-            const f32x4 s4 = *(const f32x4*)(sc + t * 4); const float vt = vv[t * 16 + wave * 2 + r];
-            const float alpha = s4[0], beta = s4[1], qkd = s4[2];
-            float rk = (S[0] * k4[0] + S[1] * k4[1]) + (S[2] * k4[2] + S[3] * k4[3]);
-            float rq = (S[0] * q4[0] + S[1] * q4[1]) + (S[2] * q4[2] + S[3] * q4[3]);
-            rk = xor16_sum(row16_sum(rk)); rq = xor16_sum(row16_sum(rq));
-            const float vn = beta * (vt - alpha * rk);
-            const float o = alpha * rq + qkd * vn;
-            S[0] = alpha * S[0] + k4[0] * vn; S[1] = alpha * S[1] + k4[1] * vn; S[2] = alpha * S[2] + k4[2] * vn; S[3] = alpha * S[3] + k4[3] * vn;
-            if (i == 0) obuf[t * 16 + wave * 2 + r] = o;
-        }
-        __syncthreads();
-        if (tid < 256 && !dry) { const int t = tid >> 4, c = tid & 15; P[(row0 + t0 + t) * LDP + PC_BQKV + 1024 + h * 128 + vs * 16 + c] = (bf16_t)f2bf(obuf[t * 16 + c]); }
-        float hv0 = 0.f, hv1 = 0.f; const int e0 = tid, e1 = tid + 512;
-        if (e0 < 3 * RAWC) hv0 = raw[16 * RAWC + e0];
-        if (e1 < 3 * RAWC) hv1 = raw[16 * RAWC + e1];
-        __syncthreads();
-        if (e0 < 3 * RAWC) raw[e0] = hv0;
-        if (e1 < 3 * RAWC) raw[e1] = hv1;
-    }
-}
-
-
 #define LDS_BARRIER() do { asm volatile("s_waitcnt lgkmcnt(0)" ::: "memory"); __builtin_amdgcn_s_barrier(); asm volatile("" ::: "memory"); } while (0)
 template <int KS> __device__ __forceinline__ f32x4 mma_tile(const bf16_t* a, int lda, const bf16_t* b, int ldb, f32x4 acc, int fr, int fq) {
 #pragma unroll
@@ -611,7 +464,23 @@
 __device__ __forceinline__ u32x2 pack4(f32x4 v) { u32x2 o; o.x = pk2(v[0], v[1]); o.y = pk2(v[2], v[3]); return o; }
 __device__ __forceinline__ f32x4 unpack4(u32x2 u) { return (f32x4){bf_lo(u.x), bf_hi(u.x), bf_lo(u.y), bf_hi(u.y)}; }
 
-__device__ __forceinline__ void bpre_unit(const Params& p, int l, int unit, unsigned char* lds, int dry) {
+struct BpreRegs { u32x4 raw[6]; u32x4 halo; float bl, al; };
+__device__ __forceinline__ void bpre_load(const Params& p, int unit, BpreRegs& R) {
+    const int tid = tid_(); const int h = unit & 3, c = (unit >> 2) & 63, b = unit >> 8;
+    const bf16_t* P = (const bf16_t*)(p.ws + WS_P); const float* sm8 = (const float*)(p.ws + WS_SM); const bf16_t* HALO = (const bf16_t*)(p.ws + WS_HALO);
+    const size_t row0 = (size_t)b * SEQ + (size_t)c * 64;
+#pragma unroll
+    for (int i2 = 0; i2 < 6; ++i2) { const int ck = tid + 512 * i2, row = ck / 48, c8 = ck % 48;
+        const int chg = c8 < 16 ? h * 128 + c8 * 8 : (c8 < 32 ? 512 + h * 128 + (c8 - 16) * 8 : 1024 + h * 128 + (c8 - 32) * 8);
+        R.raw[i2] = *(const u32x4*)(P + (row0 + row) * LDP + PC_BQKV + chg); }
+    R.halo = (u32x4){0u, 0u, 0u, 0u};
+    if (tid < 144 && c > 0) { const int row = tid / 48, c8 = tid % 48;
+        const int chg = c8 < 16 ? h * 128 + c8 * 8 : (c8 < 32 ? 512 + h * 128 + (c8 - 16) * 8 : 1024 + h * 128 + (c8 - 32) * 8);
+        R.halo = *(const u32x4*)(HALO + ((size_t)(b * 64 + c - 1) * 3 + row) * 1536 + chg); }
+    R.bl = 0.f; R.al = 0.f;
+    if (tid < 64) { R.bl = sm8[(row0 + tid) * 8 + h]; R.al = sm8[(row0 + tid) * 8 + 4 + h]; }
+}
+__device__ __forceinline__ void bpre_unit(const Params& p, int l, int unit, int next_unit, BpreRegs& R, unsigned char* lds, int dry) {
     const int tid = tid_(), lane = tid & 63, wave = tid >> 6, fr = lane & 15, fq = lane >> 4;
     const int h = unit & 3, c = (unit >> 2) & 63, b = unit >> 8;
     bf16_t* P = (bf16_t*)(p.ws + WS_P); const float* sm8 = (const float*)(p.ws + WS_SM); float* GC = (float*)(p.ws + WS_GC);
@@ -634,15 +503,10 @@
     const float a_coef = -__expf(p.a_log[l * 4 + h]); const float dtb = p.dt_bias[l * 4 + h];
     LDS_BARRIER();
 #pragma unroll
-    for (int i2 = 0; i2 < 6; ++i2) { const int ck = tid + 512 * i2, row = ck / 48, c8 = ck % 48;
-        const int chg = c8 < 16 ? h * 128 + c8 * 8 : (c8 < 32 ? 512 + h * 128 + (c8 - 16) * 8 : 1024 + h * 128 + (c8 - 32) * 8);
-        *(u32x4*)(RAW + (3 + row) * RP + c8 * 8) = *(const u32x4*)(P + (row0 + row) * LDP + PC_BQKV + chg); }
-    if (tid < 144) { const int row = tid / 48, c8 = tid % 48;
-        const int chg = c8 < 16 ? h * 128 + c8 * 8 : (c8 < 32 ? 512 + h * 128 + (c8 - 16) * 8 : 1024 + h * 128 + (c8 - 32) * 8);
-        u32x4 v = (u32x4){0u, 0u, 0u, 0u}; if (c > 0) v = *(const u32x4*)(HALO + ((size_t)(b * 64 + c - 1) * 3 + row) * 1536 + chg);
-        *(u32x4*)(RAW + row * RP + c8 * 8) = v; }
-    if (tid < 64) { const float bl = sm8[(row0 + tid) * 8 + h], al = sm8[(row0 + tid) * 8 + 4 + h]; const float xx = al + dtb; const float sp = xx > 20.f ? xx : log1pf(__expf(xx));
-        sg[tid] = a_coef * sp; sbeta[tid] = sigmoidf_(bl); }
+    for (int i2 = 0; i2 < 6; ++i2) { const int ck = tid + 512 * i2, row = ck / 48, c8 = ck % 48; *(u32x4*)(RAW + (3 + row) * RP + c8 * 8) = R.raw[i2]; }
+    if (tid < 144) { const int row = tid / 48, c8 = tid % 48; *(u32x4*)(RAW + row * RP + c8 * 8) = R.halo; }
+    if (tid < 64) { const float xx = R.al + dtb; const float sp = xx > 20.f ? xx : log1pf(__expf(xx));
+        sg[tid] = a_coef * sp; sbeta[tid] = sigmoidf_(R.bl); }
     LDS_BARRIER();
     if (tid < 64) { float s0 = 0.f, s1 = 0.f;
 #pragma unroll
@@ -718,6 +582,7 @@
 #pragma unroll
             for (int e = 0; e < 4; ++e) o[e] = (s0 + e < t) ? acc[e] * __expf(gt - sgc[s0 + e]) : 0.f;
             *(f32x4*)(AM + t * 64 + s0) = o; } }
+    if (next_unit >= 0) bpre_load(p, next_unit, R);
     LDS_BARRIER();
     if (wave == 0 && !(dry & 2)) {
         const int off = (lane >> 5) * 32, cc = lane & 31;
@@ -856,7 +721,18 @@
 __device__ __forceinline__ unsigned char* a_state_row(unsigned char* ws, size_t row0, int h, int v) {
     return ws + WS_AF + (row0 + (size_t)(v >> 1)) * 2048 + (size_t)h * 512 + (size_t)(v & 1) * 256;
 }
-__device__ __forceinline__ void ax1_unit(const Params& p, int unit, unsigned char* lds, int dry) {
+struct Ax1Regs { f32x4 fA[4], fB[4]; u32x4 vB[2], qA[2]; };
+__device__ __forceinline__ void ax1_load(const Params& p, int unit, Ax1Regs& R) {
+    const int tid = tid_(); const int h = unit & 3, c = (unit >> 2) & 63, b = unit >> 8;
+    const bf16_t* P = (const bf16_t*)(p.ws + WS_P); const float* AF = (const float*)(p.ws + WS_AF);
+    const size_t row0 = (size_t)b * SEQ + (size_t)c * 64;
+    const int rA = tid >> 3, cA = (tid & 7) * 16, tB = tid & 63, cB = (tid >> 6) * 16;
+#pragma unroll
+    for (int i = 0; i < 4; ++i) { R.fA[i] = *(const f32x4*)(AF + (row0 + rA) * 512 + h * 128 + cA + 4 * i); R.fB[i] = *(const f32x4*)(AF + (row0 + tB) * 512 + h * 128 + cB + 4 * i); }
+#pragma unroll
+    for (int i = 0; i < 2; ++i) { R.vB[i] = *(const u32x4*)(P + (row0 + tB) * LDP + PC_AI + h * 128 + cB + 8 * i); R.qA[i] = *(const u32x4*)(P + (row0 + rA) * LDP + PC_AQ + h * 128 + cA + 8 * i); }
+}
+__device__ __forceinline__ void ax1_unit(const Params& p, int unit, int next_unit, Ax1Regs& R, unsigned char* lds, int dry) {
     const int tid = tid_(), lane = tid & 63, wave = tid >> 6, fr = lane & 15, fq = lane >> 4;
     const int h = unit & 3, c = (unit >> 2) & 63, b = unit >> 8;
     bf16_t* P = (bf16_t*)(p.ws + WS_P); const float* AF = (const float*)(p.ws + WS_AF); float* DEC = (float*)(p.ws + WS_DEC);
@@ -871,18 +747,12 @@
     const int rA = tid >> 3, cA = (tid & 7) * 16;
     const int tB = tid & 63, cB = (tid >> 6) * 16;
     LDS_BARRIER();
-    f32x4 fA[4];
-#pragma unroll
-    for (int i = 0; i < 4; ++i) { fA[i] = *(const f32x4*)(AF + (row0 + rA) * 512 + h * 128 + cA + 4 * i);
+    f32x4 fA[4], fB[4]; u32x4 vB[2], qA[2];
+#pragma unroll
+    for (int i = 0; i < 4; ++i) { fA[i] = R.fA[i]; fB[i] = R.fB[i];
         *(f32x4*)(BF + rA * BP + cA + 4 * i) = (f32x4){__logf(fA[i][0]), __logf(fA[i][1]), __logf(fA[i][2]), __logf(fA[i][3])}; }
-    f32x4 fB[4]; u32x4 vB[2];
-#pragma unroll
-    for (int i = 0; i < 4; ++i) fB[i] = *(const f32x4*)(AF + (row0 + tB) * 512 + h * 128 + cB + 4 * i);
-#pragma unroll
-    for (int i = 0; i < 2; ++i) vB[i] = *(const u32x4*)(P + (row0 + tB) * LDP + PC_AI + h * 128 + cB + 8 * i);
-    u32x4 qA[2];
-#pragma unroll
-    for (int i = 0; i < 2; ++i) qA[i] = *(const u32x4*)(P + (row0 + rA) * LDP + PC_AQ + h * 128 + cA + 8 * i);
+#pragma unroll
+    for (int i = 0; i < 2; ++i) { vB[i] = R.vB[i]; qA[i] = R.qA[i]; }
     LDS_BARRIER();
     if (tid < 128) { float s = 0.f;
 #pragma unroll
@@ -913,6 +783,7 @@
           vt[0 * 72] = (bf16_t)(vB[i].x & 0xffffu); vt[1 * 72] = (bf16_t)(vB[i].x >> 16); vt[2 * 72] = (bf16_t)(vB[i].y & 0xffffu); vt[3 * 72] = (bf16_t)(vB[i].y >> 16);
           vt[4 * 72] = (bf16_t)(vB[i].z & 0xffffu); vt[5 * 72] = (bf16_t)(vB[i].z >> 16); vt[6 * 72] = (bf16_t)(vB[i].w & 0xffffu); vt[7 * 72] = (bf16_t)(vB[i].w >> 16); } }
     if (tid < 128 && !dry) DEC[(size_t)unit * 128 + tid] = __expf(BF[63 * BP + tid]);
+    if (next_unit >= 0) ax1_load(p, next_unit, R);
     LDS_BARRIER();
 #pragma unroll
     for (int i2 = 0; i2 < 2; ++i2) { const int ti = 2 * wave + i2, tm = ti >> 2, tn = ti & 3; const int t = tm * 16 + fr, s0 = tn * 16 + 4 * fq; f32x4 o = (f32x4){0.f, 0.f, 0.f, 0.f};
@@ -937,67 +808,6 @@
           for (int ks = 0; ks < 2; ++ks) acc = __builtin_amdgcn_mfma_f32_16x16x32_bf16(*(const bf16x8*)(KET + (kt * 16 + fr) * 72 + ks * 32 + fq * 8), vfr[ks], acc, 0, 0, 0);
           if (!dry) *(u32x2*)(srow + (kt * 16 + 4 * fq) * 2) = pack4(acc); } }
 }
-__device__ __forceinline__ void ax2_scan(const Params& p, int first_block, int nblocks, int dry) {
-    const int tid = tid_(); const float* DEC = (const float*)(p.ws + WS_DEC);
-    for (int gid = (bid_() - first_block) * NTHREADS + tid; gid < 16 * 8192; gid += nblocks * NTHREADS) {
-        const int bh = gid >> 13, e2 = gid & 8191, v = e2 >> 6, kp = (e2 & 63) * 2, b = bh >> 2, h = bh & 3;
-        float s0 = 0.f, s1 = 0.f;
-#pragma unroll 1
-        for (int c0 = 0; c0 < 64; c0 += 8) {
-            unsigned x[8]; f32x2 d[8];
-#pragma unroll
-            for (int j = 0; j < 8; ++j) { const int c = c0 + j; x[j] = *(const unsigned*)(a_state_row(p.ws, (size_t)b * SEQ + (size_t)c * 64, h, v) + kp * 2); d[j] = *(const f32x2*)(DEC + ((size_t)(b * 256 + c * 4 + h)) * 128 + kp); }
-#pragma unroll
-            for (int j = 0; j < 8; ++j) { const int c = c0 + j; if (!dry) *(unsigned*)(a_state_row(p.ws, (size_t)b * SEQ + (size_t)c * 64, h, v) + kp * 2) = pk2(s0, s1);
-                s0 = d[j].x * s0 + bf_lo(x[j]); s1 = d[j].y * s1 + bf_hi(x[j]); }
-        }
-    }
-}
-__device__ __forceinline__ void ax3_unit(const Params& p, int l, int unit, unsigned char* lds, int dry) {
-    const int tid = tid_(), lane = tid & 63, wave = tid >> 6, fr = lane & 15, fq = lane >> 4;
-    const int h = unit & 3, c = (unit >> 2) & 63, b = unit >> 8;
-    bf16_t* P = (bf16_t*)(p.ws + WS_P);
-    bf16_t* QH = (bf16_t*)lds;
-    bf16_t* SI = (bf16_t*)(lds + 17408);
-    float* OL = (float*)(lds + 52224);
-    const size_t row0 = (size_t)b * SEQ + (size_t)c * 64;
-    LDS_BARRIER();
-#pragma unroll
-    for (int i2 = 0; i2 < 2; ++i2) { const int ck = tid + 512 * i2, row = ck >> 4, c8 = (ck & 15) * 8;
-        *(u32x4*)(QH + row * 136 + c8) = *(const u32x4*)(P + (row0 + row) * LDP + PC_AQ + h * 128 + c8); }
-#pragma unroll
-    for (int i2 = 0; i2 < 4; ++i2) { const int ck = tid + 512 * i2, v = ck >> 4, c8 = (ck & 15) * 8;
-        *(u32x4*)(SI + v * 136 + c8) = *(const u32x4*)(a_state_row(p.ws, row0, h, v) + c8 * 2); }
-    LDS_BARRIER();
-    { const int vrow = 16 * wave + fr;
-      bf16x8 sfr[4];
-#pragma unroll
-      for (int ks = 0; ks < 4; ++ks) sfr[ks] = *(const bf16x8*)(SI + vrow * 136 + ks * 32 + fq * 8);
-#pragma unroll
-      for (int tt = 0; tt < 4; ++tt) { const int t = tt * 16 + fr;
-          f32x4 acc = unpack4(*(const u32x2*)(P + (row0 + t) * LDP + PC_AI + h * 128 + 16 * wave + 4 * fq));
-#pragma unroll
-          for (int ks = 0; ks < 4; ++ks) acc = __builtin_amdgcn_mfma_f32_16x16x32_bf16(sfr[ks], *(const bf16x8*)(QH + t * 136 + ks * 32 + fq * 8), acc, 0, 0, 0);
-          *(f32x4*)(OL + t * 132 + 16 * wave + 4 * fq) = acc; } }
-    LDS_BARRIER();
-    { const int t = tid >> 3, v0 = (tid & 7) * 16;
-      f32x4 o[4]; float ss = 0.f;
-#pragma unroll
-      for (int i = 0; i < 4; ++i) { o[i] = *(const f32x4*)(OL + t * 132 + v0 + 4 * i); ss += (o[i][0] * o[i][0] + o[i][1] * o[i][1]) + (o[i][2] * o[i][2] + o[i][3] * o[i][3]); }
-      ss += dpp_mov<0xB1>(ss); ss += dpp_mov<0x4E>(ss); ss += dpp_mov<0x141>(ss);
-      const float rs = __builtin_amdgcn_rsqf(ss * (1.0f / 128.0f) + EPS);
-      bf16_t* gp = P + (row0 + t) * LDP + PC_AG + h * 128 + v0;
-      const u32x4 g0 = *(const u32x4*)gp, g1 = *(const u32x4*)(gp + 8);
-      const float gt[16] = {bf_lo(g0.x), bf_hi(g0.x), bf_lo(g0.y), bf_hi(g0.y), bf_lo(g0.z), bf_hi(g0.z), bf_lo(g0.w), bf_hi(g0.w), bf_lo(g1.x), bf_hi(g1.x), bf_lo(g1.y), bf_hi(g1.y), bf_lo(g1.z), bf_hi(g1.z), bf_lo(g1.w), bf_hi(g1.w)};
-      unsigned w[8];
-#pragma unroll
-      for (int i = 0; i < 4; ++i) { const f32x4 nw = *(const f32x4*)(p.norm_a + l * 128 + v0 + 4 * i);
-          const float y0 = o[i][0] * rs * nw[0] * siluf_(gt[4 * i]), y1 = o[i][1] * rs * nw[1] * siluf_(gt[4 * i + 1]), y2 = o[i][2] * rs * nw[2] * siluf_(gt[4 * i + 2]), y3 = o[i][3] * rs * nw[3] * siluf_(gt[4 * i + 3]);
-          w[2 * i] = pk2(y0, y1); w[2 * i + 1] = pk2(y2, y3); }
-      if (!dry) { *(u32x4*)gp = (u32x4){w[0], w[1], w[2], w[3]}; *(u32x4*)(gp + 8) = (u32x4){w[4], w[5], w[6], w[7]}; } }
-}
-
-
 __device__ __forceinline__ void a2_block(const Params& p, int blk, unsigned char* lds) {
     const int tid = tid_(), lane = tid & 63, wave = tid >> 6, fr = lane & 15, fq = lane >> 4;
     const int bh = blk >> 3, v0 = (blk & 7) * 16, b = bh >> 2, h = bh & 3;
@@ -1101,132 +911,22 @@
         asm volatile("s_waitcnt lgkmcnt(0)" ::: "memory");
     }
 }
-__device__ __forceinline__ void mixer_c(const Params& p, int l, int unit, unsigned char* lds, int dry) {
-    const int tid = tid_(), wave = tid >> 6;
-    const int kvh = unit & 1, nb = (unit >> 1) & 31, b = unit >> 6;
-    bf16_t* P = (bf16_t*)(p.ws + WS_P);
-    bf16_t* sK = (bf16_t*)lds;
-    bf16_t* sVT = (bf16_t*)(lds + 32768);
-    float* sBias = (float*)(lds + 32768 + 64 * 264 * 2);
-    constexpr int VTP = 264;
-    const size_t rowq0 = (size_t)b * SEQ + (size_t)nb * 128;
-    __syncthreads();
-    for (int c = tid; c < 256 * 8; c += NTHREADS) {
-        const int j = c >> 3, d8 = (c & 7) * 8; u32x4 kv = (u32x4){0u, 0u, 0u, 0u}, vv = (u32x4){0u, 0u, 0u, 0u};
-        if (nb > 0 || j >= 128) { const size_t row = rowq0 - 128 + j; kv = *(const u32x4*)(P + row * LDP + PC_CK + kvh * 64 + d8); vv = *(const u32x4*)(P + row * LDP + PC_CV + kvh * 64 + d8); }
-        *(u32x4*)(sK + j * 64 + d8) = kv;
-        sVT[(d8 + 0) * VTP + j] = (bf16_t)(vv.x & 0xffff); sVT[(d8 + 1) * VTP + j] = (bf16_t)(vv.x >> 16);
-        sVT[(d8 + 2) * VTP + j] = (bf16_t)(vv.y & 0xffff); sVT[(d8 + 3) * VTP + j] = (bf16_t)(vv.y >> 16);
-        sVT[(d8 + 4) * VTP + j] = (bf16_t)(vv.z & 0xffff); sVT[(d8 + 5) * VTP + j] = (bf16_t)(vv.z >> 16);
-        sVT[(d8 + 6) * VTP + j] = (bf16_t)(vv.w & 0xffff); sVT[(d8 + 7) * VTP + j] = (bf16_t)(vv.w >> 16);
-    }
-    { const int g = tid >> 7, dist = tid & 127; sBias[g * 128 + dist] = p.rel_bias[(int)kBucket[dist] * 8 + kvh * 4 + g]; }
-    __syncthreads();
-    const int g = tid >> 7, i = tid & 127, hq = kvh * 4 + g;
-    const size_t rowq = rowq0 + i;
-    unsigned qp[32];
-#pragma unroll
-    for (int c = 0; c < 8; ++c) { const u32x4 t = *(const u32x4*)(P + rowq * LDP + PC_CQ + hq * 64 + c * 8); qp[4 * c] = t.x; qp[4 * c + 1] = t.y; qp[4 * c + 2] = t.z; qp[4 * c + 3] = t.w; }
-    float o[64];
-#pragma unroll
-    for (int d = 0; d < 64; ++d) o[d] = 0.f;
-    const float sink = p.sinks[l * 8 + hq];
-    float mrun = sink, lrun = 1.0f;
-    const int jlo = 64 * (wave & 1);
-    const bool first = (nb == 0);
-    for (int jg = 0; jg < 24; ++jg) {
-        const int j0 = jlo + jg * 8;
-        float s[8];
-#pragma unroll
-        for (int u = 0; u < 8; ++u) {
-            const int j = j0 + u; const bf16_t* kr = sK + j * 64; float a = 0.f;
-#pragma unroll
-            for (int c = 0; c < 8; ++c) { const u32x4 kk = *(const u32x4*)(kr + c * 8);
-                a = dot2u(kk.x, qp[4 * c], a);
-                a = dot2u(kk.y, qp[4 * c + 1], a);
-                a = dot2u(kk.z, qp[4 * c + 2], a);
-                a = dot2u(kk.w, qp[4 * c + 3], a); }
-            const int dist = i + 128 - j; const bool ok = (dist >= 0) && (dist < 128) && !(first && j < 128);
-            s[u] = ok ? a + sBias[g * 128 + (dist & 127)] : -1e30f;
-        }
-        float gm = fmaxf(fmaxf(fmaxf(s[0], s[1]), fmaxf(s[2], s[3])), fmaxf(fmaxf(s[4], s[5]), fmaxf(s[6], s[7])));
-        const float mnew = fmaxf(mrun, gm); const float corr = __expf(mrun - mnew); mrun = mnew;
-        float ps = 0.f; unsigned pp[4];
-        float pe[8];
-#pragma unroll
-        for (int u = 0; u < 8; ++u) { pe[u] = __expf(s[u] - mnew); }
-#pragma unroll
-        for (int u = 0; u < 4; ++u) { pp[u] = pk2(pe[2 * u], pe[2 * u + 1]); ps += bf_lo(pp[u]) + bf_hi(pp[u]); }
-        lrun = lrun * corr + ps;
-#pragma unroll
-        for (int d = 0; d < 64; ++d) {
-            const u32x4 vt = *(const u32x4*)(sVT + d * VTP + j0);
-            float a = o[d] * corr;
-            a = dot2u(vt.x, pp[0], a);
-            a = dot2u(vt.y, pp[1], a);
-            a = dot2u(vt.z, pp[2], a);
-            a = dot2u(vt.w, pp[3], a);
-            o[d] = a;
-        }
-    }
-    float inv = 1.0f / lrun;
-#if DIAG_ZERO_C
-    inv = 0.f;
-#endif
-    bf16_t* gp = P + rowq * LDP + PC_CG + hq * 64;
-#pragma unroll
-    for (int c = 0; c < 8; ++c) {
-        const u32x4 gv = *(const u32x4*)(gp + c * 8); u32x4 ov;
-        ov.x = pk2(o[8 * c + 0] * inv * siluf_(bf_lo(gv.x)), o[8 * c + 1] * inv * siluf_(bf_hi(gv.x)));
-        ov.y = pk2(o[8 * c + 2] * inv * siluf_(bf_lo(gv.y)), o[8 * c + 3] * inv * siluf_(bf_hi(gv.y)));
-        ov.z = pk2(o[8 * c + 4] * inv * siluf_(bf_lo(gv.z)), o[8 * c + 5] * inv * siluf_(bf_hi(gv.z)));
-        ov.w = pk2(o[8 * c + 6] * inv * siluf_(bf_lo(gv.w)), o[8 * c + 7] * inv * siluf_(bf_hi(gv.w)));
-        if (!dry) *(u32x4*)(gp + c * 8) = ov;
-    }
-}
-
-
-#if DIAG_NAIVE_C
-__device__ __forceinline__ void mixer_c_naive(const Params& p, int l, int unit) {
-    const int tid = tid_();
-    const int kvh = unit & 1, nb = (unit >> 1) & 31, b = unit >> 6;
-    bf16_t* P = (bf16_t*)(p.ws + WS_P);
-    const int g = tid >> 7, i = tid & 127, hq = kvh * 4 + g;
-    const size_t rowq = (size_t)b * SEQ + (size_t)nb * 128 + i;
-    float q[64], o[64];
-#pragma unroll
-    for (int d = 0; d < 64; ++d) { q[d] = bf2f(P[rowq * LDP + PC_CQ + hq * 64 + d]); o[d] = 0.f; }
-    float m = p.sinks[l * 8 + hq], lsum = 1.0f;
-    const int tpos = nb * 128 + i;
-    for (int kp = tpos - 127; kp <= tpos; ++kp) {
-        if (kp < 0) continue;
-        const size_t rowk = (size_t)b * SEQ + kp;
-        float s = 0.f;
-#pragma unroll
-        for (int d = 0; d < 64; ++d) s += q[d] * bf2f(P[rowk * LDP + PC_CK + kvh * 64 + d]);
-        s += p.rel_bias[(int)kBucket[tpos - kp] * 8 + hq];
-        const float mn = fmaxf(m, s); const float corr = __expf(m - mn); const float pe = __expf(s - mn); m = mn;
-        lsum = lsum * corr + pe;
-#pragma unroll
-        for (int d = 0; d < 64; ++d) o[d] = o[d] * corr + pe * bf2f(P[rowk * LDP + PC_CV + kvh * 64 + d]);
-    }
-    const float inv = 1.0f / lsum;
-#pragma unroll
-    for (int d = 0; d < 64; ++d) { const size_t a = rowq * LDP + PC_CG + hq * 64 + d; P[a] = (bf16_t)f2bf(o[d] * inv * siluf_(bf2f(P[a]))); }
-}
-#endif
 __device__ __forceinline__ void phase_mixers(const Params& p, int l, unsigned char* lds, int dry, int mask) {
     const int vb = bid_(), G = gridDim.x;
+    if (mask & 2) { BpreRegs R; if (vb < 1024) bpre_load(p, vb, R);
 #pragma unroll 1
-    for (int u = vb; u < 1024; u += G) { if (mask & 2) bpre_unit(p, l, u, lds, dry); if (mask & 1) ax1_unit(p, u, lds, dry); }
-    if (mask & 4) {
+        for (int u = vb; u < 1024; u += G) bpre_unit(p, l, u, (u + G < 1024) ? u + G : -1, R, lds, dry); }
+    if (mask & 1) { Ax1Regs R; if (vb < 1024) ax1_load(p, vb, R);
 #pragma unroll 1
-    for (int u = vb; u < 256; u += G) cmma_unit(p, l, u, lds, dry); }
+        for (int u = vb; u < 1024; u += G) ax1_unit(p, u, (u + G < 1024) ? u + G : -1, R, lds, dry); }
 }
 __device__ __forceinline__ void phase_scan(const Params& p, int l, unsigned char* lds, int dry, int mask) {
     const int vb = bid_();
     if (vb < 64) { if (mask & 2) bscan_block(p, vb, lds, dry); }
-    else if (vb < 192) { if ((mask & 1) && !dry) a2_block(p, vb - 64, lds); }
+    else if (vb < 192) { if ((mask & 1) && !dry) { a2_block(p, vb - 64, lds); if (vb < 128) { LDS_BARRIER(); inproj_late_tile(p, l, vb - 64, lds); } } }
+    else if (vb < 256) { if ((mask & 1) && !dry) {
+#pragma unroll 1
+        for (int u = vb - 192; u < 256; u += 64) cmma_unit(p, l, u, lds, 0); } }
 }
 __device__ __forceinline__ void phase_finalize(const Params& p, int l, int dry) {
     const int tid = tid_(), lane = tid & 63, wave = tid >> 6;
@@ -1349,63 +1049,19 @@
         __syncthreads();
         { const Params q = launder(p); const int l = launder_i(l0); phase_rowpass<0>(q, (l == 0) ? q.x : q.out, q.norm_w + (size_t)l * D, l, lds); }
         if (l0 == 0) grid.sync(); else GRID_BAR();
-#if DIAG_DUP == 1
-        { const Params q = launder(p); const int l = launder_i(l0); phase_convert_weights(q, l, lds); }
-        __syncthreads();
-        { const Params q = launder(p); const int l = launder_i(l0); phase_rowpass<0>(q, (l == 0) ? q.x : q.out, q.norm_w + (size_t)l * D, l, lds); }
-        GRID_BAR();
-#endif
-#if DIAG_DUP == 7
-        { const Params q = launder(p); const int l = launder_i(l0); phase_convert_weights(q, l, lds); }
-        GRID_BAR();
-#endif
-#if DIAG_DUP == 8
-        { const Params q = launder(p); const int l = launder_i(l0); phase_rowpass<0>(q, (l == 0) ? q.x : q.out, q.norm_w + (size_t)l * D, l, lds); }
-        GRID_BAR();
-#endif
-#if DIAG_DUP == 2
         { const Params q = launder(p); const int l = launder_i(l0); phase_inproj(q, l, lds); }
         GRID_BAR();
-#endif
-        { const Params q = launder(p); const int l = launder_i(l0); phase_inproj(q, l, lds); }
+        { const Params q = launder(p); const int l = launder_i(l0); phase_mixers(q, l, lds, 0, 3); }
         GRID_BAR();
-#if DIAG_DUP >= 10 && DIAG_DUP < 20
-        { const Params q = launder(p); const int l = launder_i(l0); phase_mixers(q, l, lds, launder_i(DIAG_DRYMODE), launder_i(DIAG_DUP - 10)); }
+        { const Params q = launder(p); const int l = launder_i(l0); phase_scan(q, l, lds, 0, 3); }
         GRID_BAR();
-#endif
-        { const Params q = launder(p); const int l = launder_i(l0); phase_mixers(q, l, lds, launder_i(0), launder_i(7)); }
-        GRID_BAR();
-#if DIAG_DUP >= 20 && DIAG_DUP < 30
-        { const Params q = launder(p); const int l = launder_i(l0); phase_scan(q, l, lds, launder_i(1), launder_i(DIAG_DUP - 20)); }
-        GRID_BAR();
-#endif
-        { const Params q = launder(p); const int l = launder_i(l0); phase_scan(q, l, lds, launder_i(0), launder_i(3)); }
-        GRID_BAR();
-#if DIAG_DUP == 9
-        { const Params q = launder(p); const int l = launder_i(l0); phase_finalize(q, l, launder_i(1)); }
-        GRID_BAR();
-#endif
-        { const Params q = launder(p); const int l = launder_i(l0); phase_finalize(q, l, launder_i(0)); }
-#if DIAG_DUP == 4
+        { const Params q = launder(p); const int l = launder_i(l0); phase_finalize(q, l, 0); }
         { const Params q = launder(p); phase_gates(q, lds); }
         GRID_BAR();
-#endif
-        { const Params q = launder(p); phase_gates(q, lds); }
-        GRID_BAR();
-#if DIAG_DUP == 5
         { const Params q = launder(p); phase_lift(q, lds); }
         GRID_BAR();
-#endif
-        { const Params q = launder(p); phase_lift(q, lds); }
-        GRID_BAR();
-#if DIAG_DUP == 30
-        if (l0 == 0) { { const Params q = launder(p); phase_outproj(q, q.x, lds); } GRID_BAR(); }
-#endif
         { const Params q = launder(p); const int l = launder_i(l0); phase_outproj(q, (l == 0) ? q.x : q.out, lds); }
         GRID_BAR();
-#if DIAG_DUP == 6
-        GRID_BAR(); GRID_BAR(); GRID_BAR(); GRID_BAR(); GRID_BAR(); GRID_BAR(); GRID_BAR(); GRID_BAR(); GRID_BAR(); GRID_BAR();
-#endif
     }
     { const Params q = launder(p); phase_rowpass<1>(q, q.out, q.final_norm, 0, lds); }
 }
```

New measurement: 1.422 ms. 6.4% less time.
